# Optimization experiments

Hardware: AMD Instinct MI355X
Metric: run time of the kernel (lower is better)

Reference implementation:

```python
"""Bidirectional hybrid encoder layer: parallel mLSTM and gated-DeltaNet mixers with Griffin-style sigmoid-gated merge.

Inputs : x (BATCH, SEQ, D_MODEL) float32 plus per-layer parameters stacked on a leading DEPTH axis.
Output : (BATCH, SEQ, D_MODEL) = final RMSNorm of the residual stream after DEPTH layers.

Per layer:
  h   = RMSNorm(x)
  P   = h @ W_in   (one combined projection; columns split among mLSTM q/k/v/o/i/f,
                    DeltaNet qkv/z/a/b and the two branch gates)
  y_m = bidirectional chunkwise mLSTM (fwd + bwd scans, own i/f gates per direction)
  y_d = centred short conv -> bidirectional chunked gated delta rule (own decay/beta per direction)
  x   = x + (sig(g_m) * (y_m @ W_bm) + sig(g_d) * (y_d @ W_bd)) @ W_out
  x   = x + relu(RMSNorm(x) @ W1)^2 @ W2
"""
import math
import jax, jax.numpy as jnp
from jax import lax
import numpy as np

D_MODEL = 2048
BATCH = 8
SEQ = 2048
DEPTH = 1

N_DIR = 2
N_BRANCH = 2
MLSTM_HEADS = 4
MLSTM_V_DIM = 256
MLSTM_QK_DIM = 128
MLSTM_W = MLSTM_HEADS * MLSTM_V_DIM
MLSTM_QK_W = MLSTM_HEADS * MLSTM_QK_DIM
MLSTM_CHUNK = 64
DELTA_HEADS = 8
DELTA_HEAD_DIM = 128
DELTA_W = DELTA_HEADS * DELTA_HEAD_DIM
DELTA_CONV = 5
DELTA_CHUNK = 64
D_FF = 4 * D_MODEL
RMS_EPS = 1e-6
L2_EPS = 1e-6
IN_SPLITS = (MLSTM_QK_W, MLSTM_QK_W, MLSTM_W, MLSTM_W,
             N_DIR * MLSTM_HEADS, N_DIR * MLSTM_HEADS,
             3 * DELTA_W, DELTA_W, N_DIR * DELTA_HEADS, N_DIR * DELTA_HEADS,
             N_BRANCH * D_MODEL)
D_IN = sum(IN_SPLITS)


def _rms_norm(x, g):
    xf = x.astype(jnp.float32)
    y = xf * lax.rsqrt(jnp.mean(xf * xf, axis=-1, keepdims=True) + RMS_EPS)
    return (y * g.astype(jnp.float32)).astype(x.dtype)


def _heads(t, n):
    b, s, w = t.shape
    return t.reshape(b, s, n, w // n).transpose(0, 2, 1, 3)


def _merge_heads(t):
    b, n, s, d = t.shape
    return t.transpose(0, 2, 1, 3).reshape(b, s, n * d)


def _dir_heads(t, n):
    b, s, _ = t.shape
    return t.astype(jnp.float32).reshape(b, s, N_DIR, n).transpose(2, 0, 3, 1)


def _flip(t):
    return jnp.flip(t, axis=2)


def _to_chunks(t, size):
    s = t.shape[2]
    t = t.reshape(t.shape[:2] + (s // size, size) + t.shape[3:])
    return jnp.moveaxis(t, 2, 0)


def _from_chunks(t):
    t = jnp.moveaxis(t, 0, 2)
    return t.reshape(t.shape[:2] + (t.shape[2] * t.shape[3],) + t.shape[4:])


def _l2_normalize(t):
    return t * lax.rsqrt(jnp.sum(t * t, axis=-1, keepdims=True) + L2_EPS)


def _mlstm_chunk_scan(q, k, v, i_pre, logf):
    """Stabilised mLSTM, chunkwise-parallel, one direction.
    q, k: (B,H,S,DK) (k pre-scaled), v: (B,H,S,DV), i_pre / logf: (B,H,S) float32.
    State carried across chunks: C~ (B,H,DK,DV), n~ (B,H,DK), m (B,H), with C = C~ * exp(m).
    Output h_t = C_t q_t / max(|n_t . q_t|, 1), computed as C~q / max(|n~q|, exp(-m_t))."""
    b_, h_, s_, dk = q.shape
    dv = v.shape[-1]
    L = MLSTM_CHUNK
    qc, kc, vc, ic, fc = (_to_chunks(t, L) for t in (q, k, v, i_pre, logf))
    causal = jnp.tril(jnp.ones((L, L), dtype=bool))

    def step(carry, inp):
        c_st, n_st, m_st = carry
        qj, kj, vj, ij, fj = inp
        bcum = jnp.cumsum(fj, axis=-1)
        log_intra = jnp.where(causal, bcum[..., :, None] - bcum[..., None, :] + ij[..., None, :], -jnp.inf)
        log_inter = bcum + m_st[..., None]
        m_row = jnp.maximum(log_inter, jnp.max(log_intra, axis=-1))
        w_intra = jnp.exp(log_intra - m_row[..., None])
        w_inter = jnp.exp(log_inter - m_row)
        scores = jnp.einsum('bhld,bhsd->bhls', qj, kj) * w_intra
        num = (jnp.einsum('bhls,bhsv->bhlv', scores, vj)
               + w_inter[..., None] * jnp.einsum('bhld,bhdv->bhlv', qj, c_st))
        den = jnp.sum(scores, axis=-1) + w_inter * jnp.einsum('bhld,bhd->bhl', qj, n_st)
        h_out = num / jnp.maximum(jnp.abs(den), jnp.exp(-m_row))[..., None]
        b_last = bcum[..., -1]
        log_state = b_last[..., None] - bcum + ij
        m_new = jnp.maximum(b_last + m_st, jnp.max(log_state, axis=-1))
        w_state = jnp.exp(log_state - m_new[..., None])
        decay = jnp.exp(b_last + m_st - m_new)
        c_new = decay[..., None, None] * c_st + jnp.einsum('bhs,bhsd,bhsv->bhdv', w_state, kj, vj)
        n_new = decay[..., None] * n_st + jnp.einsum('bhs,bhsd->bhd', w_state, kj)
        return (c_new, n_new, m_new), h_out

    carry0 = (jnp.zeros((b_, h_, dk, dv), q.dtype),
              jnp.zeros((b_, h_, dk), q.dtype),
              jnp.full((b_, h_), -jnp.inf, q.dtype))
    _, h_all = lax.scan(step, carry0, (qc, kc, vc, ic, fc))
    return _from_chunks(h_all)


def _gated_delta_chunk_scan(q, k, v, g, beta):
    """Chunked gated delta rule, one direction.
    S_t = exp(g_t) (I - beta_t k_t k_t^T) S_{t-1} + beta_t k_t v_t^T ; o_t = S_t^T q_t.
    q, k: (B,H,S,DK) l2-normalised (q pre-scaled), v: (B,H,S,DV), g (log decay), beta: (B,H,S).
    Within a chunk the WY factors U = T(beta V), W = T(beta K exp(G)) use
    T = (I + strict_lower(diag(beta) K K^T * Gamma))^{-1}, applied by unit lower triangular solve."""
    b_, h_, s_, dk = q.shape
    dv = v.shape[-1]
    L = DELTA_CHUNK
    qc, kc, vc, gc, bc = (_to_chunks(t, L) for t in (q, k, v, g, beta))
    gc = jnp.cumsum(gc, axis=-1)
    lower = jnp.tril(jnp.ones((L, L), dtype=bool))
    strict = jnp.tril(jnp.ones((L, L), dtype=bool), -1)
    gamma = jnp.exp(jnp.where(lower, gc[..., :, None] - gc[..., None, :], -jnp.inf))
    kb = kc * bc[..., None]
    a_mat = jnp.where(strict, jnp.einsum('nbhid,nbhjd->nbhij', kb, kc) * gamma, 0.0) + jnp.eye(L, dtype=q.dtype)
    u = lax.linalg.triangular_solve(a_mat, vc * bc[..., None], left_side=True, lower=True, unit_diagonal=True)
    w = lax.linalg.triangular_solve(a_mat, kb * jnp.exp(gc)[..., None], left_side=True, lower=True, unit_diagonal=True)
    attn = jnp.einsum('nbhid,nbhjd->nbhij', qc, kc) * gamma
    qg = qc * jnp.exp(gc)[..., None]
    g_last = gc[..., -1]
    kd = kc * jnp.exp(g_last[..., None] - gc)[..., None]

    def step(state, inp):
        qg_c, kd_c, u_c, w_c, attn_c, gl = inp
        v_new = u_c - jnp.einsum('bhld,bhdv->bhlv', w_c, state)
        o = jnp.einsum('bhld,bhdv->bhlv', qg_c, state) + jnp.einsum('bhls,bhsv->bhlv', attn_c, v_new)
        state = jnp.exp(gl)[..., None, None] * state + jnp.einsum('bhld,bhlv->bhdv', kd_c, v_new)
        return state, o

    s0 = jnp.zeros((b_, h_, dk, dv), q.dtype)
    _, o_all = lax.scan(step, s0, (qg, kd, u, w, attn, g_last))
    return _from_chunks(o_all)


def _mlstm_mixer(q, k, v, o_pre, i_pre, f_pre, i_bias, f_bias, norm_g):
    f32 = jnp.float32
    qh = _heads(q, MLSTM_HEADS).astype(f32)
    kh = _heads(k, MLSTM_HEADS).astype(f32) * (MLSTM_QK_DIM ** -0.5)
    vh = _heads(v, MLSTM_HEADS).astype(f32)
    ig = _dir_heads(i_pre, MLSTM_HEADS) + i_bias.astype(f32)[:, None, :, None]
    lf = jax.nn.log_sigmoid(_dir_heads(f_pre, MLSTM_HEADS) + f_bias.astype(f32)[:, None, :, None])
    h_fwd = _mlstm_chunk_scan(qh, kh, vh, ig[0], lf[0])
    h_bwd = _flip(_mlstm_chunk_scan(_flip(qh), _flip(kh), _flip(vh), _flip(ig[1]), _flip(lf[1])))
    h = h_fwd + h_bwd
    h = h * lax.rsqrt(jnp.mean(h * h, axis=-1, keepdims=True) + RMS_EPS)
    h = h * norm_g.astype(f32).reshape(MLSTM_HEADS, 1, MLSTM_V_DIM)
    return (jax.nn.sigmoid(o_pre.astype(f32)) * _merge_heads(h)).astype(q.dtype)


def _gated_deltanet_mixer(qkv, z, a_pre, b_pre, conv_w, a_log, dt_bias, norm_g):
    f32 = jnp.float32
    ch = qkv.shape[-1]
    pad = DELTA_CONV // 2
    qkv = lax.conv_general_dilated(qkv, conv_w[:, None, :], window_strides=(1,), padding=[(pad, pad)],
                                   dimension_numbers=('NWC', 'WIO', 'NWC'), feature_group_count=ch)
    qkv = jax.nn.silu(qkv)
    q, k, v = jnp.split(qkv, 3, axis=-1)
    qh = _l2_normalize(_heads(q, DELTA_HEADS).astype(f32)) * (DELTA_HEAD_DIM ** -0.5)
    kh = _l2_normalize(_heads(k, DELTA_HEADS).astype(f32))
    vh = _heads(v, DELTA_HEADS).astype(f32)
    a = _dir_heads(a_pre, DELTA_HEADS) + dt_bias.astype(f32)[:, None, :, None]
    g = -jnp.exp(a_log.astype(f32))[:, None, :, None] * jax.nn.softplus(a)
    beta = jax.nn.sigmoid(_dir_heads(b_pre, DELTA_HEADS))
    o_fwd = _gated_delta_chunk_scan(qh, kh, vh, g[0], beta[0])
    o_bwd = _flip(_gated_delta_chunk_scan(_flip(qh), _flip(kh), _flip(vh), _flip(g[1]), _flip(beta[1])))
    o = o_fwd + o_bwd
    o = o * lax.rsqrt(jnp.mean(o * o, axis=-1, keepdims=True) + RMS_EPS) * norm_g.astype(f32)
    return (_merge_heads(o) * jax.nn.silu(z.astype(f32))).astype(z.dtype)


def setup_inputs(seed: int = 0) -> dict:
    key = jax.random.key(seed)
    ks = jax.random.split(key, 20)
    f32 = jnp.float32

    def dense(k, fan_in, fan_out):
        return jax.random.normal(k, (DEPTH, fan_in, fan_out), f32) * (fan_in ** -0.5)

    def gain(k, n):
        return 1.0 + 0.02 * jax.random.normal(k, (DEPTH, n), f32)

    dt = jnp.exp(jax.random.uniform(ks[8], (DEPTH, N_DIR, DELTA_HEADS), f32, math.log(1e-3), math.log(1e-1)))
    return {
        "x": jax.random.normal(ks[0], (BATCH, SEQ, D_MODEL), f32),
        "norm1_g": gain(ks[1], D_MODEL),
        "w_in": dense(ks[2], D_MODEL, D_IN),
        "mlstm_i_bias": 0.1 * jax.random.normal(ks[3], (DEPTH, N_DIR, MLSTM_HEADS), f32),
        "mlstm_f_bias": jax.random.uniform(ks[4], (DEPTH, N_DIR, MLSTM_HEADS), f32, 3.0, 6.0),
        "mlstm_norm_g": gain(ks[5], MLSTM_W),
        "delta_conv_w": jax.random.normal(ks[6], (DEPTH, DELTA_CONV, 3 * DELTA_W), f32) * (DELTA_CONV ** -0.5),
        "delta_a_log": jnp.log(jax.random.uniform(ks[7], (DEPTH, N_DIR, DELTA_HEADS), f32, 1.0, 16.0)),
        "delta_dt_bias": dt + jnp.log(-jnp.expm1(-dt)),
        "delta_norm_g": gain(ks[9], DELTA_HEAD_DIM),
        "w_branch_m": dense(ks[10], MLSTM_W, D_MODEL),
        "w_branch_d": dense(ks[11], DELTA_W, D_MODEL),
        "w_out": dense(ks[12], D_MODEL, D_MODEL),
        "norm2_g": gain(ks[13], D_MODEL),
        "w_ff1": dense(ks[14], D_MODEL, D_FF),
        "w_ff2": dense(ks[15], D_FF, D_MODEL),
        "norm_f_g": 1.0 + 0.02 * jax.random.normal(ks[16], (D_MODEL,), f32),
    }


def reference(x, norm1_g, w_in, mlstm_i_bias, mlstm_f_bias, mlstm_norm_g, delta_conv_w, delta_a_log,
              delta_dt_bias, delta_norm_g, w_branch_m, w_branch_d, w_out, norm2_g, w_ff1, w_ff2, norm_f_g):
    split_points = np.cumsum(IN_SPLITS)[:-1].tolist()
    for l in range(DEPTH):
        h = _rms_norm(x, norm1_g[l])
        proj = h @ w_in[l]
        (m_q, m_k, m_v, m_o, m_i, m_f, d_qkv, d_z, d_a, d_b, gates) = jnp.split(proj, split_points, axis=-1)
        y_m = _mlstm_mixer(m_q, m_k, m_v, m_o, m_i, m_f, mlstm_i_bias[l], mlstm_f_bias[l], mlstm_norm_g[l])
        y_d = _gated_deltanet_mixer(d_qkv, d_z, d_a, d_b, delta_conv_w[l], delta_a_log[l], delta_dt_bias[l],
                                    delta_norm_g[l])
        g_m, g_d = jnp.split(gates, 2, axis=-1)
        mixed = jax.nn.sigmoid(g_m) * (y_m @ w_branch_m[l]) + jax.nn.sigmoid(g_d) * (y_d @ w_branch_d[l])
        x = x + mixed @ w_out[l]
        h = _rms_norm(x, norm2_g[l])
        x = x + jnp.square(jax.nn.relu(h @ w_ff1[l])) @ w_ff2[l]
    return _rms_norm(x, norm_f_g)
```

## Files before the change

kernel.hip:

```cpp
#include <hip/hip_runtime.h>
#include <cstdio>
#include <cstdint>

#ifndef MK_N_LAUNCHES
#define MK_N_LAUNCHES 1
#endif
constexpr int MROWS = 16384;
namespace pg8 {
#define PG8_LAS __attribute__((address_space(3)))
typedef unsigned short bf16_t;
typedef short bf16x8 __attribute__((ext_vector_type(8)));
typedef float f32x4 __attribute__((ext_vector_type(4)));
typedef unsigned u32x4 __attribute__((ext_vector_type(4)));
constexpr int BM = 256, BK = 64, HALF = 128, HTB = HALF * BK * 2  , STAGE_BYTES = 8 * HTB, NXCD = 8, WGM = 8;

__host__ __device__ __forceinline__ int lds_byte(int r, int c) { const int st = (r >> 4) * 2 + (c >> 5), rr = r & 15, cc = c & 31, ob = rr * 64 + cc * 2; return st * 1024 + (ob ^ (((ob >> 9) & 1) << 5)); }
__host__ __device__ __forceinline__ void stage_rc(int b, int& R, int& C) { const int st = b / 1024, sb = b % 1024, swz = sb ^ (((sb >> 9) & 1) << 5); R = (st >> 1) * 16 + swz / 64; C = (st & 1) * 32 + (swz % 64) / 2; }
__host__ __device__ __forceinline__ int perm32(int rho) { const int n = rho >> 4, i = rho & 15; return 8 * (i >> 2) + 4 * n + (i & 3); }

struct Unit { int pm, pn; };
struct Gemm { const bf16_t* A; const bf16_t* Bt; int M, N, K; };

struct StaticOrder {
    int nM, nN, nwg, G, c;
    __host__ __device__ void init(int M, int N, int G_, int c_) { nM = M / BM; nN = N / BM; nwg = nM * nN; G = G_; c = c_; }
    __host__ __device__ bool next(int i, Unit& u) const {
        const long L = (long)i * G + c; if (L >= nwg) return false;
        int wgid = (int)L; { const int q = nwg / NXCD, r = nwg % NXCD, xcd = wgid % NXCD, off = wgid / NXCD; wgid = (xcd < r ? xcd * (q + 1) : r * (q + 1) + (xcd - r) * q) + off; }
        const int nig = WGM * nN, gid = wgid / nig, fm = gid * WGM, gsz = (nM - fm) < WGM ? (nM - fm) : WGM;
        u.pm = fm + ((wgid % nig) % gsz); u.pn = (wgid % nig) / gsz; return true;
    }
    __device__ __forceinline__ void a_ready(const Unit&) const {}
    __device__ __forceinline__ void done(const Unit&) const {}
};

__device__ __forceinline__ unsigned cvt_pk_bf16(float lo, float hi) { unsigned r; asm volatile("v_cvt_pk_bf16_f32 %0, %1, %2" : "=v"(r) : "v"(lo), "v"(hi)); return r; }
typedef float f32x2 __attribute__((ext_vector_type(2)));
typedef unsigned u32x2 __attribute__((ext_vector_type(2)));
__device__ __forceinline__ float bf_lo(unsigned w) { return __uint_as_float(w << 16); }
__device__ __forceinline__ float bf_hi(unsigned w) { return __uint_as_float(w & 0xffff0000u); }
__device__ __forceinline__ float fsigmoid(float x) { return __builtin_amdgcn_rcpf(1.0f + __expf(-x)); }

struct EpiProj {
    static constexpr bool PERM = true, AFTER_DRAIN = false;
    bf16_t* P; float* gates;
    __device__ __forceinline__ void operator()(const f32x4 (&acc)[2][2][4][2], const Unit& u, int wr, int wc, int fr, int fq) const {
        const int row0 = u.pm * BM + wr * 64 + fr;
        if (u.pn < 44) {
            bf16_t* base = P + (size_t)u.pn * ((size_t)MROWS * 256) + wc * 32 + 8 * fq;
#pragma unroll
            for (int ai = 0; ai < 2; ++ai)
#pragma unroll
                for (int m = 0; m < 4; ++m) { bf16_t* rowp = base + (size_t)(row0 + ai * HALF + m * 16) * 256;
#pragma unroll
                    for (int bj = 0; bj < 2; ++bj) { const f32x4 v0 = acc[ai][bj][m][0], v1 = acc[ai][bj][m][1];
                        u32x4 w; w.x = cvt_pk_bf16(v0[0], v0[1]); w.y = cvt_pk_bf16(v0[2], v0[3]); w.z = cvt_pk_bf16(v1[0], v1[1]); w.w = cvt_pk_bf16(v1[2], v1[3]);
                        *(u32x4*)(rowp + bj * HALF) = w; } }
        } else if (wc < 2) {
#pragma unroll
            for (int ai = 0; ai < 2; ++ai)
#pragma unroll
                for (int m = 0; m < 4; ++m) { float* rp = gates + (size_t)(row0 + ai * HALF + m * 16) * 64 + wc * 32 + 8 * fq;
                    *(f32x4*)rp = acc[ai][0][m][0]; *(f32x4*)(rp + 4) = acc[ai][0][m][1]; }
        }
    }
};

struct EpiBranch {
    static constexpr bool PERM = true, AFTER_DRAIN = false;
    const bf16_t* G; bf16_t* O;
    __device__ __forceinline__ void operator()(const f32x4 (&acc)[2][2][4][2], const Unit& u, int wr, int wc, int fr, int fq) const {
        const int br = u.pn >> 3, pn = u.pn & 7, pm = u.pm & 63;
        const int row0 = pm * BM + wr * 64 + fr, cl = wc * 32 + 8 * fq;
        const bf16_t* gbase = G + (size_t)(28 + 8 * br + pn) * ((size_t)MROWS * 256) + cl;
        bf16_t* obase = O + pn * 256 + cl;
#pragma unroll
        for (int ai = 0; ai < 2; ++ai)
#pragma unroll
            for (int m = 0; m < 4; ++m) { const size_t r = (size_t)(row0 + ai * HALF + m * 16);
#pragma unroll
                for (int bj = 0; bj < 2; ++bj) {
                    const u32x4 gv = *(const u32x4*)(gbase + r * 256 + bj * HALF);
                    const f32x4 a0 = acc[ai][bj][m][0], a1 = acc[ai][bj][m][1];
                    float v[8];
                    v[0] = a0[0] * fsigmoid(bf_lo(gv.x)); v[1] = a0[1] * fsigmoid(bf_hi(gv.x)); v[2] = a0[2] * fsigmoid(bf_lo(gv.y)); v[3] = a0[3] * fsigmoid(bf_hi(gv.y));
                    v[4] = a1[0] * fsigmoid(bf_lo(gv.z)); v[5] = a1[1] * fsigmoid(bf_hi(gv.z)); v[6] = a1[2] * fsigmoid(bf_lo(gv.w)); v[7] = a1[3] * fsigmoid(bf_hi(gv.w));
                    bf16_t* op = obase + r * 2048 + bj * HALF;
                    if (br) { const u32x4 pv = *(const u32x4*)op;
                        v[0] += bf_lo(pv.x); v[1] += bf_hi(pv.x); v[2] += bf_lo(pv.y); v[3] += bf_hi(pv.y); v[4] += bf_lo(pv.z); v[5] += bf_hi(pv.z); v[6] += bf_lo(pv.w); v[7] += bf_hi(pv.w); }
                    u32x4 w; w.x = cvt_pk_bf16(v[0], v[1]); w.y = cvt_pk_bf16(v[2], v[3]); w.z = cvt_pk_bf16(v[4], v[5]); w.w = cvt_pk_bf16(v[6], v[7]);
                    *(u32x4*)op = w; } }
    }
};
struct BranchOrder {
    StaticOrder so;
    __host__ __device__ void init(int G_, int c_) { so.init(MROWS, 2048, G_, c_); }
    __host__ __device__ bool next(int i, Unit& u) const { Unit t; if (!so.next(i >> 1, t)) return false; const int br = i & 1; u.pm = t.pm + 64 * br; u.pn = t.pn + 8 * br; return true; }
    __device__ __forceinline__ void a_ready(const Unit&) const {}
    __device__ __forceinline__ void done(const Unit&) const {}
};

struct EpiResid {
    static constexpr bool PERM = false, AFTER_DRAIN = false;
    const float* base; float* out; int ldc;
    __device__ __forceinline__ void operator()(const f32x4 (&acc)[2][2][4][2], const Unit& u, int wr, int wc, int fr, int fq) const {
        const int col0 = u.pn * BM + wc * 32 + 4 * fq;
#pragma unroll
        for (int ai = 0; ai < 2; ++ai)
#pragma unroll
            for (int m = 0; m < 4; ++m) { const size_t off = (size_t)(u.pm * BM + ai * HALF + wr * 64 + m * 16 + fr) * ldc + col0;
#pragma unroll
                for (int bj = 0; bj < 2; ++bj)
#pragma unroll
                    for (int n = 0; n < 2; ++n) { const f32x4 bs = *(const f32x4*)(base + off + bj * HALF + n * 16); *(f32x4*)(out + off + bj * HALF + n * 16) = bs + acc[ai][bj][m][n]; } }
    }
};

struct EpiRelu2 {
    static constexpr bool PERM = true, AFTER_DRAIN = false;
    bf16_t* O; int ldc;
    __device__ __forceinline__ void operator()(const f32x4 (&acc)[2][2][4][2], const Unit& u, int wr, int wc, int fr, int fq) const {
        const int row0 = u.pm * BM + wr * 64 + fr, col0 = u.pn * BM + wc * 32 + 8 * fq;
#pragma unroll
        for (int ai = 0; ai < 2; ++ai)
#pragma unroll
            for (int m = 0; m < 4; ++m) { bf16_t* rowp = O + (size_t)(row0 + ai * HALF + m * 16) * ldc + col0;
#pragma unroll
                for (int bj = 0; bj < 2; ++bj) { f32x4 v0 = acc[ai][bj][m][0], v1 = acc[ai][bj][m][1];
#pragma unroll
                    for (int e = 0; e < 4; ++e) { const float a = fmaxf(v0[e], 0.f), b = fmaxf(v1[e], 0.f); v0[e] = a * a; v1[e] = b * b; }
                    u32x4 w; w.x = cvt_pk_bf16(v0[0], v0[1]); w.y = cvt_pk_bf16(v0[2], v0[3]); w.z = cvt_pk_bf16(v1[0], v1[1]); w.w = cvt_pk_bf16(v1[2], v1[3]);
                    *(u32x4*)(rowp + bj * HALF) = w; } }
    }
};
template <class Epi, class Sched, bool ALIGN_EPI = false, bool SP2 = false>
__device__ __forceinline__ void gemm_phase(PG8_LAS unsigned char* lds, const Gemm g, const Sched& S, const Epi& E) {
    const int tid = threadIdx.x, wid = __builtin_amdgcn_readfirstlane(tid >> 6), lane = tid & 63, wr = wid >> 2, wc = wid & 3, fr = lane & 15, fq = lane >> 4;
    const int K = g.K, nt = K / BK;
    unsigned voffA[2], voffB[2];
#pragma unroll
    for (int i = 0; i < 2; ++i) { int R, C; stage_rc(tid * 16 + i * 8192, R, C); const int Rb = Epi::PERM ? ((R & ~31) + perm32(R & 31)) : R;
        voffA[i] = (unsigned)(R * K + C) * 2u; voffB[i] = (unsigned)(Rb * K + C) * 2u; }
    const size_t kstep = (size_t)(BK * 2);
    const size_t hstep = (size_t)HALF * K * 2;
    const size_t tstep = 2 * hstep;
    const unsigned ldsw = (unsigned)wid * 1024u;
    const int aoff = lds_byte(wr * 64 + fr, fq * 8), boff = lds_byte(wc * 32 + fr, fq * 8);
#define PG8_SA(b, h) (((b) * 2 + (h)) * HTB)
#define PG8_SB(b, h) ((4 + (b) * 2 + (h)) * HTB)
#define PG8_STAGE(bufoff, gbase, voff) do { _Pragma("unroll") for (int _i = 0; _i < 2; ++_i) \
        __builtin_amdgcn_global_load_lds((const unsigned*)((const char*)(gbase) + (voff)[_i]), (PG8_LAS unsigned*)(lds + (bufoff) + ldsw + _i * 8192), 16, 0, 0); } while (0)
#define PG8_LDA(dst, b, h) do { _Pragma("unroll") for (int m = 0; m < 4; ++m) _Pragma("unroll") for (int k = 0; k < 2; ++k) dst[m][k] = *(const PG8_LAS bf16x8*)(lds + PG8_SA(b, h) + aoff + m * 2048 + k * 1024); } while (0)
#define PG8_LDB(dst, b, h) do { _Pragma("unroll") for (int n = 0; n < 2; ++n) _Pragma("unroll") for (int k = 0; k < 2; ++k) dst[n][k] = *(const PG8_LAS bf16x8*)(lds + PG8_SB(b, h) + boff + n * 2048 + k * 1024); } while (0)
#define PG8_MMA(ai, bj, At, Bt) do { __builtin_amdgcn_s_setprio(1); _Pragma("unroll") for (int m = 0; m < 4; ++m) _Pragma("unroll") for (int n = 0; n < 2; ++n) _Pragma("unroll") for (int k = 0; k < 2; ++k) \
        acc[ai][bj][m][n] = __builtin_amdgcn_mfma_f32_16x16x32_bf16(Bt[n][k], At[m][k], acc[ai][bj][m][n], 0, 0, 0); __builtin_amdgcn_s_setprio(0); } while (0)
#define PG8_WAIT_V(n) asm volatile("s_waitcnt vmcnt(" #n ")" ::: "memory")
#define PG8_WAIT_L(n) asm volatile("s_waitcnt lgkmcnt(" #n ")" ::: "memory")
#define PG8_BAR __builtin_amdgcn_s_barrier()
#define PG8_SCHED __builtin_amdgcn_sched_barrier(0)
    Unit cur, nxt; int ui = 0;
    if (!S.next(0, cur)) return;
    f32x4 acc[2][2][4][2];
#pragma unroll
    for (int a = 0; a < 2; ++a)
#pragma unroll
        for (int b = 0; b < 2; ++b)
#pragma unroll
            for (int m = 0; m < 4; ++m)
#pragma unroll
                for (int n = 0; n < 2; ++n) acc[a][b][m][n] = (f32x4){0.f, 0.f, 0.f, 0.f};
    bf16x8 At[4][2], B0[2][2], B1[2][2];
    const char* cA = (const char*)g.A + (size_t)cur.pm * tstep; const char* cB = (const char*)g.Bt + (size_t)cur.pn * tstep;
    S.a_ready(cur);
    if constexpr (SP2) {
        PG8_STAGE(PG8_SB(0, 0), cB, voffB); PG8_STAGE(PG8_SB(0, 1), cB + hstep, voffB); PG8_STAGE(PG8_SA(0, 0), cA, voffA); PG8_STAGE(PG8_SA(0, 1), cA + hstep, voffA);
        if (wr == 1) PG8_BAR;
        PG8_WAIT_V(2); PG8_BAR;
        PG8_STAGE(PG8_SB(1, 0), cB + kstep, voffB); PG8_STAGE(PG8_SA(1, 0), cA + kstep, voffA); PG8_STAGE(PG8_SB(1, 1), cB + hstep + kstep, voffB);
        PG8_WAIT_V(6); PG8_BAR;
    } else {
        PG8_STAGE(PG8_SB(0, 0), cB, voffB); PG8_STAGE(PG8_SA(0, 0), cA, voffA); PG8_STAGE(PG8_SB(0, 1), cB + hstep, voffB); PG8_STAGE(PG8_SA(0, 1), cA + hstep, voffA);
        if (wr == 1) PG8_BAR;
        PG8_WAIT_V(4); PG8_BAR;
        PG8_STAGE(PG8_SB(1, 0), cB + kstep, voffB); PG8_STAGE(PG8_SA(1, 0), cA + kstep, voffA); PG8_STAGE(PG8_SB(1, 1), cB + hstep + kstep, voffB);
        PG8_WAIT_V(6); PG8_BAR;
    }
    for (;;) {
        const bool has_next = S.next(ui + 1, nxt);
        const char* nA = has_next ? (const char*)g.A + (size_t)nxt.pm * tstep : cA; const char* nB = has_next ? (const char*)g.Bt + (size_t)nxt.pn * tstep : cB;
        for (int t = 0; t < nt; t += 2) {
            const bool last = (t == nt - 2);
            const char* a1 = cA + (size_t)(t + 1) * kstep;
            const char* a2 = last ? nA : cA + (size_t)(t + 2) * kstep; const char* b2 = last ? nB : cB + (size_t)(t + 2) * kstep;
            const char* a3 = a2 + kstep; const char* b3 = b2 + kstep;
            if (last && has_next) S.a_ready(nxt);
            if constexpr (SP2) {
            PG8_LDB(B0, 0, 0); PG8_LDB(B1, 0, 1); PG8_SCHED; PG8_LDA(At, 0, 0); PG8_STAGE(PG8_SA(1, 1), a1 + hstep, voffA);
            PG8_WAIT_V(8); PG8_WAIT_L(0); PG8_BAR; PG8_MMA(0, 0, At, B0); PG8_MMA(0, 1, At, B1); PG8_BAR; PG8_SCHED;
            PG8_LDA(At, 0, 1); PG8_STAGE(PG8_SB(0, 0), b2, voffB); PG8_STAGE(PG8_SB(0, 1), b2 + hstep, voffB); PG8_STAGE(PG8_SA(0, 0), a2, voffA);
            PG8_WAIT_V(8); PG8_WAIT_L(0); PG8_BAR; PG8_MMA(1, 0, At, B0); PG8_MMA(1, 1, At, B1); PG8_BAR; PG8_SCHED;
            PG8_LDB(B0, 1, 0); PG8_LDB(B1, 1, 1); PG8_SCHED; PG8_LDA(At, 1, 0); PG8_STAGE(PG8_SA(0, 1), a2 + hstep, voffA);
            PG8_WAIT_V(8); PG8_WAIT_L(0); PG8_BAR; PG8_MMA(0, 0, At, B0); PG8_MMA(0, 1, At, B1); PG8_BAR; PG8_SCHED;
            PG8_LDA(At, 1, 1); PG8_STAGE(PG8_SB(1, 0), b3, voffB); PG8_STAGE(PG8_SB(1, 1), b3 + hstep, voffB); PG8_STAGE(PG8_SA(1, 0), a3, voffA);
            PG8_WAIT_V(8); PG8_WAIT_L(0); PG8_BAR; PG8_MMA(1, 0, At, B0); PG8_MMA(1, 1, At, B1); PG8_BAR; PG8_SCHED;
            } else {
            PG8_LDB(B0, 0, 0); PG8_SCHED; PG8_LDA(At, 0, 0); PG8_STAGE(PG8_SA(1, 1), a1 + hstep, voffA);
            PG8_WAIT_L(8); PG8_BAR; PG8_WAIT_L(0); PG8_MMA(0, 0, At, B0); PG8_BAR; PG8_SCHED;
            PG8_LDB(B1, 0, 1); PG8_STAGE(PG8_SB(0, 0), b2, voffB);
            PG8_BAR; PG8_WAIT_L(0); PG8_MMA(0, 1, At, B1); PG8_BAR;
            PG8_LDA(At, 0, 1); PG8_STAGE(PG8_SA(0, 0), a2, voffA);
            PG8_BAR; PG8_WAIT_L(0); PG8_MMA(1, 0, At, B0); PG8_BAR; PG8_SCHED;
            PG8_STAGE(PG8_SB(0, 1), b2 + hstep, voffB);
            PG8_WAIT_V(6); PG8_BAR; PG8_MMA(1, 1, At, B1); PG8_BAR;
            PG8_LDB(B0, 1, 0); PG8_SCHED; PG8_LDA(At, 1, 0); PG8_STAGE(PG8_SA(0, 1), a2 + hstep, voffA);
            PG8_WAIT_L(8); PG8_BAR; PG8_WAIT_L(0); PG8_MMA(0, 0, At, B0); PG8_BAR; PG8_SCHED;
            PG8_LDB(B1, 1, 1); PG8_STAGE(PG8_SB(1, 0), b3, voffB);
            PG8_BAR; PG8_WAIT_L(0); PG8_MMA(0, 1, At, B1); PG8_BAR;
            PG8_LDA(At, 1, 1); PG8_STAGE(PG8_SA(1, 0), a3, voffA);
            PG8_BAR; PG8_WAIT_L(0); PG8_MMA(1, 0, At, B0); PG8_BAR; PG8_SCHED;
            PG8_STAGE(PG8_SB(1, 1), b3 + hstep, voffB);
            PG8_WAIT_V(6); PG8_BAR; PG8_MMA(1, 1, At, B1); PG8_BAR;
            }
        }
        if constexpr (ALIGN_EPI) { if (wr == 0) PG8_BAR; }
        if constexpr (!Epi::AFTER_DRAIN) { E(acc, cur, wr, wc, fr, fq); S.done(cur); }
        if (!has_next) break;
#pragma unroll
        for (int a = 0; a < 2; ++a)
#pragma unroll
            for (int b = 0; b < 2; ++b)
#pragma unroll
                for (int m = 0; m < 4; ++m)
#pragma unroll
                    for (int n = 0; n < 2; ++n) acc[a][b][m][n] = (f32x4){0.f, 0.f, 0.f, 0.f};
        cur = nxt; cA = nA; cB = nB; ++ui;
        if constexpr (ALIGN_EPI) { if (wr == 1) PG8_BAR; }
    }
    PG8_WAIT_V(0);
    if constexpr (!ALIGN_EPI) { if (wr == 0) PG8_BAR; }
    PG8_BAR;
    if constexpr (Epi::AFTER_DRAIN) { E.fused(acc, cur, wr, wc, fr, fq, lds, wid, lane); S.done(cur); }
#undef PG8_SA
#undef PG8_SB
#undef PG8_STAGE
#undef PG8_LDA
#undef PG8_LDB
#undef PG8_MMA
#undef PG8_WAIT_V
#undef PG8_WAIT_L
#undef PG8_BAR
#undef PG8_SCHED
}
}
constexpr int NWAVES = 8;
constexpr int N_LAUNCHES = MK_N_LAUNCHES;
constexpr int PER_PHASE = 11;
constexpr int SEQ = 2048, DM = 2048, DFF = 8192, NPROJ_IN = 11312, NPROJ_PAD = 11520;
constexpr float RMS_EPS = 1e-6f;
constexpr size_t MiB = 1u << 20;
constexpr size_t BLK = (size_t)MROWS * 256;
constexpr size_t WS_CTL = 0, CTL_ZERO_BYTES = 1 * MiB;
constexpr size_t WS_GATES = 1 * MiB, WS_WBM = 5 * MiB, WS_WBD = 9 * MiB, WS_WOUT = 13 * MiB, WS_PROJ = 21 * MiB, WS_WIN = 373 * MiB, WS_XN = 418 * MiB;
constexpr size_t WS_DQ = 373 * MiB, WS_DK = 405 * MiB, WS_DV = 437 * MiB;
constexpr size_t WS_HM = 117 * MiB, WS_ODF = 181 * MiB, WS_ODB = 469 * MiB;
constexpr size_t WS_YM = 21 * MiB, WS_YD = 53 * MiB, WS_MIX = 373 * MiB;
constexpr size_t WS_XN2 = 437 * MiB, WS_W1T = 21 * MiB, WS_W2T = 53 * MiB, WS_HFF = 117 * MiB, WS_END = 501 * MiB;
constexpr int CW_BAR = 4096;
constexpr int LDS_BYTES = 163840;
constexpr int MISC_OFF = LDS_BYTES - 256;

#define GAS __attribute__((address_space(1)))
#define LAS __attribute__((address_space(3)))
typedef unsigned short bf16;
typedef unsigned v4u __attribute__((ext_vector_type(4)));
typedef unsigned v2u __attribute__((ext_vector_type(2)));
typedef float f32x4 __attribute__((ext_vector_type(4)));
typedef short bf16x8 __attribute__((ext_vector_type(8)));
typedef GAS unsigned gu32;
#define RLX_AGENT __ATOMIC_RELAXED, __HIP_MEMORY_SCOPE_AGENT
#define LDS_WAIT() asm volatile("s_waitcnt lgkmcnt(0)" ::: "memory")
#define VM_WAIT() asm volatile("s_waitcnt vmcnt(0)" ::: "memory")
__device__ __forceinline__ unsigned f2bf(float f) { unsigned u = __builtin_bit_cast(unsigned, f); return (u + 0x7fffu + ((u >> 16) & 1u)) >> 16; }
__device__ __forceinline__ unsigned pk2(float lo, float hi) { return f2bf(lo) | (f2bf(hi) << 16); }
__device__ __forceinline__ float bflo(unsigned w) { return __uint_as_float(w << 16); }
__device__ __forceinline__ float bfhi(unsigned w) { return __uint_as_float(w & 0xffff0000u); }
__device__ __forceinline__ float bfel(const v4u& v, int i) { const unsigned w = v[i >> 1]; return (i & 1) ? bfhi(w) : bflo(w); }
#define MFMA16(a, b, c) __builtin_amdgcn_mfma_f32_16x16x32_bf16((a), (b), (c), 0, 0, 0)
__device__ __forceinline__ bf16x8 ldfrag(const LAS unsigned char* p) { return *(const LAS bf16x8*)p; }
__device__ __forceinline__ void st8(LAS unsigned char* p, const f32x4& v) { v2u w; w.x = pk2(v[0], v[1]); w.y = pk2(v[2], v[3]); *(LAS v2u*)p = w; }
#define XB_TMO      128
#define XB_XCNT(j)  (256  + 64 * (j))
#define XB_XSUB(j)  (1280 + 64 * (j))
#define XB_XGEN(j)  (2304 + 64 * (j))
#define XB_TOP      3328
#define XB_TOPGEN   3392
#define XCD_BAR_WORDS 3456
#define XB_SPIN_CAP (1u << 18)

__device__ __forceinline__ unsigned xb_ld(unsigned* p)              { return __hip_atomic_load(p, __ATOMIC_RELAXED, __HIP_MEMORY_SCOPE_AGENT); }
__device__ __forceinline__ unsigned xb_add(unsigned* p, unsigned v) { return __hip_atomic_fetch_add(p, v, __ATOMIC_RELAXED, __HIP_MEMORY_SCOPE_AGENT); }
__device__ __forceinline__ unsigned xb_xcc_id() { return (unsigned)__builtin_amdgcn_s_getreg((3 << 11) | 20) & 0xFu; }
#define XB_SPIN(cond, bar) do { unsigned _sp = 0; while (cond) { __builtin_amdgcn_s_sleep(1); \
    if ((++_sp & 255u) == 0u) { if (xb_ld(&(bar)[XB_TMO])) break; if (_sp > XB_SPIN_CAP) { atomicAdd(&(bar)[XB_TMO], 1u); break; } } } } while (0)

struct XcdBarrier {
    unsigned* bar; unsigned x;
    volatile LAS unsigned* st;
};

__device__ __forceinline__ XcdBarrier xcd_barrier_post(unsigned* bar, volatile LAS unsigned* st) {
    XcdBarrier b; b.bar = bar; b.x = xb_xcc_id(); b.st = st;
    if (threadIdx.x == 0) (void)xb_add(&bar[XB_XCNT(b.x)], 1u);
    return b;
}
__device__ __forceinline__ void xcd_barrier_complete(unsigned* bar, unsigned x, unsigned& nloc, unsigned& nx) {
    const unsigned G = gridDim.x * gridDim.y * gridDim.z;
    unsigned sum, cnt, mine, sp = 0u;
    for (;;) {
        sum = 0u; cnt = 0u; mine = 0u;
#pragma unroll
        for (unsigned j = 0; j < 16; ++j) { const unsigned c = xb_ld(&bar[XB_XCNT(j)]); sum += c; cnt += (c > 0u) ? 1u : 0u; mine = (j == x) ? c : mine; }
        if (sum == G) break;
        __builtin_amdgcn_s_sleep(1);
        if ((++sp & 255u) == 0u) { if (xb_ld(&bar[XB_TMO])) break; if (sp > XB_SPIN_CAP) { atomicAdd(&bar[XB_TMO], 1u); break; } }
    }
    nloc = mine > 0u ? mine : 1u; nx = cnt > 0u ? cnt : 1u;
}

__device__ __forceinline__ void xcd_barrier(const XcdBarrier& b) {
    asm volatile("s_waitcnt vmcnt(0)" ::: "memory");
    __syncthreads();
    if (threadIdx.x == 0) {
        unsigned* bar = b.bar;
        __builtin_amdgcn_s_waitcnt(0);
        unsigned nloc = b.st[0], nx = b.st[1];
        if (nloc == 0u) { xcd_barrier_complete(bar, b.x, nloc, nx); b.st[0] = nloc; b.st[1] = nx; }
        const unsigned old = xb_add(&bar[XB_XSUB(b.x)], 1u);
        const unsigned gen = old / nloc;
        if (old + 1u == (gen + 1u) * nloc) {
            __builtin_amdgcn_fence(__ATOMIC_RELEASE, "agent");
            asm volatile("s_waitcnt vmcnt(0)" ::: "memory");
            const unsigned og = xb_add(&bar[XB_TOP], 1u);
            const unsigned tg = og / nx;
            if (og + 1u == (tg + 1u) * nx) xb_add(&bar[XB_TOPGEN], 1u);
            else XB_SPIN(xb_ld(&bar[XB_TOPGEN]) == tg, bar);
            __builtin_amdgcn_fence(__ATOMIC_ACQUIRE, "agent");
            xb_add(&bar[XB_XGEN(b.x)], 1u);
            asm volatile("s_waitcnt vmcnt(0)" ::: "memory");
        } else {
            XB_SPIN(xb_ld(&bar[XB_XGEN(b.x)]) == gen, bar);
            __builtin_amdgcn_fence(__ATOMIC_ACQUIRE, "agent");
            asm volatile("s_waitcnt vmcnt(0)" ::: "memory");
        }
    }
    __syncthreads();
}
struct Frame {
    LAS unsigned char* lds;
    volatile LAS unsigned* MISC;
    gu32* ctl;
    int tid, lane, wave;
    int vcu, G;
    float* out;
    unsigned char* ws;
};
__device__ __forceinline__ float wave_sum(float v) {
#pragma unroll
    for (int o = 1; o < 64; o <<= 1) v += __shfl_xor(v, o);
    return v;
}
__device__ __forceinline__ int win_map(int n) {
    if (n < 3072) return n;
    if (n < 3088) return 11264 + (n - 3072);
    if (n < 7184) return n - 16;
    if (n < 7216) return 11264 + 16 + (n - 7184);
    return n - 48;
}
__device__ __forceinline__ void tr_item(const float* W, int K, int N, bf16* WT, LAS float* scr, int item, int lane, bool remap) {
    const int nblk = (N + 31) / 32, kb = item / nblk, nb = item % nblk, k0 = 64 * kb, n0 = 32 * nb;
    const int nn = n0 + (lane & 31); const bool okc = nn < N;
#pragma unroll 8
    for (int i = 0; i < 32; ++i) { const int kk = 2 * i + (lane >> 5); scr[kk * 33 + (lane & 31)] = okc ? W[(size_t)(k0 + kk) * N + nn] : 0.f; }
    LDS_WAIT(); asm volatile("" ::: "memory");
    const int c = lane & 7;
#pragma unroll
    for (int j = 0; j < 4; ++j) { const int n = (lane >> 3) + 8 * j; const LAS float* s = scr + (8 * c) * 33 + n;
        v4u o; o.x = pk2(s[0 * 33], s[1 * 33]); o.y = pk2(s[2 * 33], s[3 * 33]); o.z = pk2(s[4 * 33], s[5 * 33]); o.w = pk2(s[6 * 33], s[7 * 33]);
        if (n0 + n < N) { const int row = remap ? win_map(n0 + n) : (n0 + n); *(v4u*)(WT + (size_t)row * K + k0 + 8 * c) = o; } }
    LDS_WAIT(); asm volatile("" ::: "memory");
}
__device__ __forceinline__ void rms_row_bf16(int lane, const float* xrow, const float* g, bf16* orow) {
    const f32x4* xr = (const f32x4*)xrow + lane; const f32x4* gr = (const f32x4*)g + lane;
    f32x4 v[8]; float s = 0.f;
#pragma unroll
    for (int j = 0; j < 8; ++j) { v[j] = xr[64 * j]; s += (v[j].x * v[j].x + v[j].y * v[j].y) + (v[j].z * v[j].z + v[j].w * v[j].w); }
    const float r = 1.0f / sqrtf(wave_sum(s) * (1.f / 2048.f) + RMS_EPS);
    v2u* o8 = (v2u*)orow + lane;
#pragma unroll
    for (int j = 0; j < 8; ++j) { const f32x4 gg = gr[64 * j]; v2u w; w.x = pk2(v[j].x * r * gg.x, v[j].y * r * gg.y); w.y = pk2(v[j].z * r * gg.z, v[j].w * r * gg.w); o8[64 * j] = w; }
}
__device__ __forceinline__ void rms_row_f32(int lane, const float* xrow, const float* g, float* orow) {
    const f32x4* xr = (const f32x4*)xrow + lane; const f32x4* gr = (const f32x4*)g + lane;
    f32x4 v[8]; float s = 0.f;
#pragma unroll
    for (int j = 0; j < 8; ++j) { v[j] = xr[64 * j]; s += (v[j].x * v[j].x + v[j].y * v[j].y) + (v[j].z * v[j].z + v[j].w * v[j].w); }
    const float r = 1.0f / sqrtf(wave_sum(s) * (1.f / 2048.f) + RMS_EPS);
    f32x4* o = (f32x4*)orow + lane;
#pragma unroll
    for (int j = 0; j < 8; ++j) { const f32x4 gg = gr[64 * j]; o[64 * j] = (v[j] * r) * gg; }
}

__device__ __forceinline__ void p0_prologue(Frame& F, const float* x, const float* n1g, const float* w_in, const float* w_bm, const float* w_bd, const float* w_out) {
    LAS float* scr = (LAS float*)(F.lds + F.wave * 16384);
    const int gw = F.vcu * NWAVES + F.wave, NGW = F.G * NWAVES;
    bf16* WIN = (bf16*)(F.ws + WS_WIN); bf16* WBM = (bf16*)(F.ws + WS_WBM); bf16* WBD = (bf16*)(F.ws + WS_WBD); bf16* WOUT = (bf16*)(F.ws + WS_WOUT); bf16* XN = (bf16*)(F.ws + WS_XN);
    constexpr int I_IN = (DM / 64) * ((NPROJ_IN + 31) / 32), I_B = (1024 / 64) * (DM / 32), I_O = (DM / 64) * (DM / 32);
    constexpr int NITEMS = I_IN + 2 * I_B + I_O;
    for (int it = gw; it < NITEMS; it += NGW) {
        int r = it;
        if (r < I_IN) { tr_item(w_in, DM, NPROJ_IN, WIN, scr, r, F.lane, true); continue; } r -= I_IN;
        if (r < I_B) { tr_item(w_bm, 1024, DM, WBM, scr, r, F.lane, false); continue; } r -= I_B;
        if (r < I_B) { tr_item(w_bd, 1024, DM, WBD, scr, r, F.lane, false); continue; } r -= I_B;
        tr_item(w_out, DM, DM, WOUT, scr, r, F.lane, false);
    }
    { v4u* z = (v4u*)(WIN + (size_t)(11264 + 48) * DM); const int nz = (NPROJ_PAD - 11264 - 48) * DM / 8;
      for (int i = gw * 64 + F.lane; i < nz; i += NGW * 64) z[i] = (v4u){0u, 0u, 0u, 0u}; }
    for (int m = gw; m < MROWS; m += NGW) rms_row_bf16(F.lane, x + (size_t)m * DM, n1g, XN + (size_t)m * DM);
}

__device__ __forceinline__ void p2_conv(Frame& F, const float* convw) {
    const int gw = F.vcu * NWAVES + F.wave, NGW = F.G * NWAVES, lane = F.lane;
    const bf16* PROJ = (const bf16*)(F.ws + WS_PROJ);
    bf16* DQ = (bf16*)(F.ws + WS_DQ); bf16* DK = (bf16*)(F.ws + WS_DK); bf16* DV = (bf16*)(F.ws + WS_DV);
    constexpr int NIT = 24 * (MROWS / 8);
    for (int it = gw; it < NIT; it += NGW) {
        const int gI = it % 24, tb8 = it / 24, m0 = tb8 * 8, b = m0 >> 11, t0 = m0 & 2047;
        const int c0 = gI * 128;
        const bf16* src = PROJ + (size_t)(12 + (c0 >> 8)) * BLK + (c0 & 255) + 2 * lane;
        float x0[12], x1[12];
#pragma unroll
        for (int i = 0; i < 12; ++i) { const int tp = t0 - 2 + i; unsigned wv = 0u;
            if (tp >= 0 && tp < SEQ) wv = *(const unsigned*)(src + (size_t)(b * SEQ + tp) * 256);
            x0[i] = bflo(wv); x1[i] = bfhi(wv); }
        float cw0[5], cw1[5];
#pragma unroll
        for (int i = 0; i < 5; ++i) { const float* cp = convw + (size_t)i * 3072 + c0 + 2 * lane; cw0[i] = cp[0]; cw1[i] = cp[1]; }
        bf16* dst = (gI < 8 ? DQ : (gI < 16 ? DK : DV)) + (size_t)m0 * 1024 + (c0 & 1023) + 2 * lane;
#pragma unroll
        for (int o = 0; o < 8; ++o) {
            float y0 = 0.f, y1 = 0.f;
#pragma unroll
            for (int i = 0; i < 5; ++i) { y0 += cw0[i] * x0[o + i]; y1 += cw1[i] * x1[o + i]; }
            float s0 = y0 / (1.0f + expf(-y0)), s1 = y1 / (1.0f + expf(-y1));
            if (gI < 16) { const float ss = wave_sum(s0 * s0 + s1 * s1); float r = 1.0f / sqrtf(ss + 1e-6f); if (gI < 8) r *= 0.08838834764831845f; s0 *= r; s1 *= r; }
            *(unsigned*)(dst + (size_t)o * 1024) = pk2(s0, s1);
        }
    }
}

constexpr int ML_QP = 0, ML_KS = 25600, ML_VS = 43008, ML_KWT = 60416, ML_VC = 78848, ML_VC_BYTES = 57600, ML_VEC = 136448;
constexpr float ML_SCALE = 0.08838834764831845f;
__device__ __forceinline__ void mlstm_unit(Frame& F, int unit, const float* m_ib, const float* m_fb) {
    const int tid = F.tid, lane = F.lane, w = F.wave, fr = lane & 15, fq = lane >> 4;
    const int half = unit & 1, dir = (unit >> 1) & 1, h = (unit >> 2) & 3, b = unit >> 4;
    LAS unsigned char* L = F.lds;
    LAS float* vec = (LAS float*)(L + ML_VEC);
    for (int i = tid; i < ML_VC_BYTES / 16; i += 512) ((LAS v4u*)(L + ML_VC))[i] = (v4u){0u, 0u, 0u, 0u};
    __syncthreads();
    if (tid < 32) ((LAS unsigned*)(L + ML_VC + 128 * 400))[tid] = 0x3f803f80u;
    f32x4 accS[9];
#pragma unroll
    for (int t = 0; t < 9; ++t) accS[t] = (f32x4){0.f, 0.f, 0.f, 0.f};
    float m_st = -1e30f;
    const bf16* PROJ = (const bf16*)(F.ws + WS_PROJ);
    const float* GATES = (const float*)(F.ws + WS_GATES);
    const bf16* Qg = PROJ + (size_t)(h >> 1) * BLK + (h & 1) * 128;
    const bf16* Kg = PROJ + (size_t)(2 + (h >> 1)) * BLK + (h & 1) * 128;
    const bf16* Vg = PROJ + (size_t)(4 + h) * BLK + half * 128;
    bf16* Hout = (bf16*)(F.ws + WS_HM) + (size_t)dir * MROWS * 1024 + h * 256 + half * 128;
    const float ib = m_ib[dir * 4 + h], fb = m_fb[dir * 4 + h];
    const int sr = tid >> 4, sc = tid & 15;
    for (int j = 0; j < 32; ++j) {
        v4u q[2], k[2], v[2];
#pragma unroll
        for (int p = 0; p < 2; ++p) { const int tt = j * 64 + sr + 32 * p, t = dir ? (SEQ - 1 - tt) : tt; const size_t mrow = (size_t)(b * SEQ + t);
            q[p] = *(const v4u*)(Qg + mrow * 256 + sc * 8); k[p] = *(const v4u*)(Kg + mrow * 256 + sc * 8); v[p] = *(const v4u*)(Vg + mrow * 256 + sc * 8); }
        if (w == 0) {
            const int tt = j * 64 + lane, t = dir ? (SEQ - 1 - tt) : tt; const size_t mrow = (size_t)(b * SEQ + t);
            const float ig = GATES[mrow * 64 + dir * 4 + h] + ib;
            const float fp = GATES[mrow * 64 + 8 + dir * 4 + h] + fb;
            const float lf = fp >= 0.f ? -log1pf(expf(-fp)) : fp - log1pf(expf(fp));
            float bc = lf;
#pragma unroll
            for (int o = 1; o < 64; o <<= 1) { const float t2 = __shfl_up(bc, o); if (lane >= o) bc += t2; }
            const float a = ig - bc;
            float am = a;
#pragma unroll
            for (int o = 1; o < 64; o <<= 1) { const float t2 = __shfl_up(am, o); if (lane >= o) am = fmaxf(am, t2); }
            const float Ml = fmaxf(m_st, am);
            const float M63 = __shfl(Ml, 63), bl = __shfl(bc, 63);
            vec[lane] = a; vec[64 + lane] = Ml; vec[128 + lane] = expf(-(bc + Ml)); vec[192 + lane] = expf(m_st - Ml) * ML_SCALE; vec[256 + lane] = expf(a - M63);
            if (lane == 0) vec[320] = expf(m_st - M63);
            m_st = bl + M63;
        }
#pragma unroll
        for (int p = 0; p < 2; ++p) { const int r = sr + 32 * p;
            *(LAS v4u*)(L + ML_QP + r * 400 + 128 + sc * 16) = q[p]; *(LAS v4u*)(L + ML_KS + r * 272 + sc * 16) = k[p]; *(LAS v4u*)(L + ML_VS + r * 272 + sc * 16) = v[p]; }
        __syncthreads();
        {
            const int s = tid & 63; const float ws = vec[256 + s];
#pragma unroll
            for (int p = 0; p < 2; ++p) { const int c = (tid >> 6) + 8 * p;
                const v4u kk = *(const LAS v4u*)(L + ML_KS + s * 272 + c * 16), vv = *(const LAS v4u*)(L + ML_VS + s * 272 + c * 16);
#pragma unroll
                for (int i = 0; i < 8; ++i) {
                    *(LAS unsigned short*)(L + ML_KWT + (c * 8 + i) * 144 + s * 2) = (unsigned short)f2bf(bfel(kk, i) * ws);
                    const unsigned wv = vv[i >> 1]; *(LAS unsigned short*)(L + ML_VC + (c * 8 + i) * 400 + s * 2) = (unsigned short)((i & 1) ? (wv >> 16) : (wv & 0xffffu)); } }
        }
        __syncthreads();
        {
            const int lt = w & 3, l = lt * 16 + fr; const float Ml = vec[64 + l];
#pragma unroll
            for (int s2 = 0; s2 < 2; ++s2) { const int st = (w >> 2) * 2 + s2;
                f32x4 acc = (f32x4){0.f, 0.f, 0.f, 0.f};
                if (st <= lt) {
#pragma unroll
                    for (int ks = 0; ks < 4; ++ks) acc = MFMA16(ldfrag(L + ML_KS + (st * 16 + fr) * 272 + ks * 64 + fq * 16), ldfrag(L + ML_QP + l * 400 + 128 + ks * 64 + fq * 16), acc); }
                f32x4 pv;
#pragma unroll
                for (int r = 0; r < 4; ++r) { const int s = st * 16 + 4 * fq + r; pv[r] = (s <= l) ? acc[r] * ML_SCALE * expf(fminf(vec[s] - Ml, 0.f)) : 0.f; }
                st8(L + ML_QP + l * 400 + (st * 16 + 4 * fq) * 2, pv); }
        }
        __syncthreads();
        {
            const int lt = w & 3, dq = w >> 2, l = lt * 16 + fr;
            f32x4 aPV[5], aQC[5];
#pragma unroll
            for (int t = 0; t < 5; ++t) { aPV[t] = (f32x4){0.f, 0.f, 0.f, 0.f}; aQC[t] = (f32x4){0.f, 0.f, 0.f, 0.f}; }
            bf16x8 bq[6];
#pragma unroll
            for (int ks = 0; ks < 6; ++ks) bq[ks] = ldfrag(L + ML_QP + l * 400 + ks * 64 + fq * 16);
#pragma unroll
            for (int t = 0; t < 5; ++t) { const int tile = (t < 4) ? (dq * 4 + t) : 8;
#pragma unroll
                for (int ks = 0; ks < 6; ++ks) { const bf16x8 a = ldfrag(L + ML_VC + (tile * 16 + fr) * 400 + ks * 64 + fq * 16);
                    if (ks < 2) aPV[t] = MFMA16(a, bq[ks], aPV[t]); else aQC[t] = MFMA16(a, bq[ks], aQC[t]); } }
            const float wi = vec[192 + l], eml = vec[128 + l];
            float den = aPV[4][0] + wi * aQC[4][0];
            den = __shfl(den, fr);
            const float inv = 1.0f / fmaxf(fabsf(den), eml);
            const int tt = j * 64 + l, t = dir ? (SEQ - 1 - tt) : tt; const size_t mrow = (size_t)(b * SEQ + t);
#pragma unroll
            for (int t4 = 0; t4 < 4; ++t4) { const f32x4 nv = (aPV[t4] + aQC[t4] * wi) * inv; v2u o; o.x = pk2(nv[0], nv[1]); o.y = pk2(nv[2], nv[3]);
                *(v2u*)(Hout + mrow * 1024 + (dq * 4 + t4) * 16 + 4 * fq) = o; }
        }
        {
            const float decay = vec[320];
            bf16x8 ak[2];
#pragma unroll
            for (int ks = 0; ks < 2; ++ks) ak[ks] = ldfrag(L + ML_KWT + (w * 16 + fr) * 144 + ks * 64 + fq * 16);
#pragma unroll
            for (int t = 0; t < 9; ++t) { accS[t] = accS[t] * decay;
#pragma unroll
                for (int ks = 0; ks < 2; ++ks) accS[t] = MFMA16(ak[ks], ldfrag(L + ML_VC + (t * 16 + fr) * 400 + ks * 64 + fq * 16), accS[t]); }
        }
        __syncthreads();
#pragma unroll
        for (int t = 0; t < 9; ++t) st8(L + ML_VC + (t * 16 + fr) * 400 + 128 + (w * 16 + 4 * fq) * 2, accS[t]);
    }
    __syncthreads();
}

constexpr int DN_ST = 0, DN_QS = 34816, DN_AT = 52224, DN_KDT = 61440, DN_VBT = 79872, DN_KBT = 98304, DN_KS = 116736, DN_VS = 134144, DN_VEC = 151552;
constexpr int DN_PA = DN_KS, DN_PT = DN_KS + 9216, DN_XA = DN_KS + 18432, DN_WL = DN_KBT;
__device__ __forceinline__ void delta_unit(Frame& F, int unit, const float* d_alog, const float* d_dtb) {
    const int tid = F.tid, lane = F.lane, w = F.wave, fr = lane & 15, fq = lane >> 4;
    const int dir = unit & 1, h = (unit >> 1) & 7, b = unit >> 4;
    LAS unsigned char* L = F.lds;
    LAS float* vec = (LAS float*)(L + DN_VEC);
    for (int i = tid; i < 34816 / 16; i += 512) ((LAS v4u*)(L + DN_ST))[i] = (v4u){0u, 0u, 0u, 0u};
    f32x4 accS[8];
#pragma unroll
    for (int t = 0; t < 8; ++t) accS[t] = (f32x4){0.f, 0.f, 0.f, 0.f};
    const float* GATES = (const float*)(F.ws + WS_GATES);
    const bf16* Qg = (const bf16*)(F.ws + WS_DQ) + h * 128; const bf16* Kg = (const bf16*)(F.ws + WS_DK) + h * 128; const bf16* Vg = (const bf16*)(F.ws + WS_DV) + h * 128;
    bf16* Oout = (bf16*)(F.ws + (dir ? WS_ODB : WS_ODF)) + h * 128;
    const float Aexp = expf(d_alog[dir * 8 + h]), dtb = d_dtb[dir * 8 + h];
    const int sr = tid >> 4, sc = tid & 15;
    const int tb = w & 3, ta0 = (w >> 2) * 2;
    for (int j = 0; j < 32; ++j) {
        v4u q[2], k[2], v[2];
#pragma unroll
        for (int p = 0; p < 2; ++p) { const int tt = j * 64 + sr + 32 * p, t = dir ? (SEQ - 1 - tt) : tt; const size_t mrow = (size_t)(b * SEQ + t);
            q[p] = *(const v4u*)(Qg + mrow * 1024 + sc * 8); k[p] = *(const v4u*)(Kg + mrow * 1024 + sc * 8); v[p] = *(const v4u*)(Vg + mrow * 1024 + sc * 8); }
        if (w == 0) {
            const int tt = j * 64 + lane, t = dir ? (SEQ - 1 - tt) : tt; const size_t mrow = (size_t)(b * SEQ + t);
            const float ap = GATES[mrow * 64 + 16 + dir * 8 + h] + dtb, bp = GATES[mrow * 64 + 32 + dir * 8 + h];
            const float sp = ap > 0.f ? ap + log1pf(expf(-ap)) : log1pf(expf(ap));
            const float g = -Aexp * sp, beta = 1.0f / (1.0f + expf(-bp));
            float gc = g;
#pragma unroll
            for (int o = 1; o < 64; o <<= 1) { const float t2 = __shfl_up(gc, o); if (lane >= o) gc += t2; }
            const float gl = __shfl(gc, 63);
            vec[lane] = gc; vec[64 + lane] = beta; vec[128 + lane] = expf(gc); vec[192 + lane] = expf(gl - gc);
            if (lane == 0) vec[256] = expf(gl);
        }
#pragma unroll
        for (int p = 0; p < 2; ++p) { const int r = sr + 32 * p;
            *(LAS v4u*)(L + DN_QS + r * 272 + sc * 16) = q[p]; *(LAS v4u*)(L + DN_KS + r * 272 + sc * 16) = k[p]; *(LAS v4u*)(L + DN_VS + r * 272 + sc * 16) = v[p]; }
        __syncthreads();
        {
            const int s = tid & 63; const float bs = vec[64 + s], fkd = vec[192 + s], fkb = bs * vec[128 + s];
#pragma unroll
            for (int p = 0; p < 2; ++p) { const int c = (tid >> 6) + 8 * p;
                const v4u kk = *(const LAS v4u*)(L + DN_KS + s * 272 + c * 16), vv = *(const LAS v4u*)(L + DN_VS + s * 272 + c * 16);
#pragma unroll
                for (int i = 0; i < 8; ++i) { const float kf = bfel(kk, i), vf = bfel(vv, i); const int ro = (c * 8 + i) * 144 + s * 2;
                    *(LAS unsigned short*)(L + DN_KDT + ro) = (unsigned short)f2bf(kf * fkd);
                    *(LAS unsigned short*)(L + DN_KBT + ro) = (unsigned short)f2bf(kf * fkb);
                    *(LAS unsigned short*)(L + DN_VBT + ro) = (unsigned short)f2bf(vf * bs); } }
        }
        __syncthreads();
        f32x4 accX[2];
        {
            f32x4 aKK[2], aQK[2];
#pragma unroll
            for (int x = 0; x < 2; ++x) { aKK[x] = (f32x4){0.f, 0.f, 0.f, 0.f}; aQK[x] = (f32x4){0.f, 0.f, 0.f, 0.f}; }
#pragma unroll
            for (int ks = 0; ks < 4; ++ks) {
                const bf16x8 kb = ldfrag(L + DN_KS + (tb * 16 + fr) * 272 + ks * 64 + fq * 16), qb = ldfrag(L + DN_QS + (tb * 16 + fr) * 272 + ks * 64 + fq * 16);
#pragma unroll
                for (int x = 0; x < 2; ++x) { const bf16x8 ka = ldfrag(L + DN_KS + ((ta0 + x) * 16 + fr) * 272 + ks * 64 + fq * 16);
                    aKK[x] = MFMA16(ka, kb, aKK[x]); aQK[x] = MFMA16(ka, qb, aQK[x]); } }
            __syncthreads();
            const int bI = tb * 16 + fr; const float gcb = vec[bI], betab = vec[64 + bI];
#pragma unroll
            for (int x = 0; x < 2; ++x) { const int a0 = (ta0 + x) * 16 + 4 * fq;
                f32x4 vat, vna, vnt, vxa;
#pragma unroll
                for (int r = 0; r < 4; ++r) { const int aI = a0 + r; const float gca = vec[aI], betaa = vec[64 + aI];
                    vat[r] = (aI <= bI) ? aQK[x][r] * expf(fminf(gcb - gca, 0.f)) : 0.f;
                    vna[r] = (aI < bI) ? -betab * aKK[x][r] * expf(fminf(gcb - gca, 0.f)) : 0.f;
                    vnt[r] = (bI < aI) ? -betaa * aKK[x][r] * expf(fminf(gca - gcb, 0.f)) : 0.f;
                    vxa[r] = vna[r] + ((aI == bI) ? 1.0f : 0.f); }
                accX[x] = vxa;
                st8(L + DN_AT + bI * 144 + a0 * 2, vat); st8(L + DN_PA + bI * 144 + a0 * 2, vna); st8(L + DN_PT + bI * 144 + a0 * 2, vnt); st8(L + DN_XA + bI * 144 + a0 * 2, vxa); }
        }
        __syncthreads();
        for (int kk = 1; kk <= 6; ++kk) {
            f32x4 aPA[2], aPT[2];
#pragma unroll
            for (int x = 0; x < 2; ++x) { aPA[x] = (f32x4){0.f, 0.f, 0.f, 0.f}; aPT[x] = (f32x4){0.f, 0.f, 0.f, 0.f}; }
#pragma unroll
            for (int ks = 0; ks < 2; ++ks) {
                const int ko = ks * 64 + fq * 16;
                const bf16x8 pa_b = ldfrag(L + DN_PA + (tb * 16 + fr) * 144 + ko), pt_b = ldfrag(L + DN_PT + (tb * 16 + fr) * 144 + ko), xa_b = ldfrag(L + DN_XA + (tb * 16 + fr) * 144 + ko);
#pragma unroll
                for (int x = 0; x < 2; ++x) {
                    const bf16x8 pt_a = ldfrag(L + DN_PT + ((ta0 + x) * 16 + fr) * 144 + ko), pa_a = ldfrag(L + DN_PA + ((ta0 + x) * 16 + fr) * 144 + ko);
                    if (kk >= 2) accX[x] = MFMA16(pt_a, xa_b, accX[x]);
                    if (kk <= 5) { aPA[x] = MFMA16(pt_a, pa_b, aPA[x]); aPT[x] = MFMA16(pa_a, pt_b, aPT[x]); } } }
            __syncthreads();
            const int bI = tb * 16 + fr;
#pragma unroll
            for (int x = 0; x < 2; ++x) { const int a0 = (ta0 + x) * 16 + 4 * fq;
                if (kk >= 2) st8(L + DN_XA + bI * 144 + a0 * 2, accX[x]);
                if (kk <= 5) { st8(L + DN_PA + bI * 144 + a0 * 2, aPA[x]); st8(L + DN_PT + bI * 144 + a0 * 2, aPT[x]); } }
            __syncthreads();
        }
        f32x4 accU[4];
        {
            f32x4 accW[4];
#pragma unroll
            for (int lt = 0; lt < 4; ++lt) { accU[lt] = (f32x4){0.f, 0.f, 0.f, 0.f}; accW[lt] = (f32x4){0.f, 0.f, 0.f, 0.f}; }
#pragma unroll
            for (int ks = 0; ks < 2; ++ks) { const int ko = ks * 64 + fq * 16;
                const bf16x8 vb = ldfrag(L + DN_VBT + (w * 16 + fr) * 144 + ko), kb = ldfrag(L + DN_KBT + (w * 16 + fr) * 144 + ko);
#pragma unroll
                for (int lt = 0; lt < 4; ++lt) { const bf16x8 tf = ldfrag(L + DN_XA + (lt * 16 + fr) * 144 + ko);
                    accU[lt] = MFMA16(tf, vb, accU[lt]); accW[lt] = MFMA16(kb, tf, accW[lt]); } }
            __syncthreads();
#pragma unroll
            for (int lt = 0; lt < 4; ++lt) { const f32x4 nw = -accW[lt]; st8(L + DN_WL + (lt * 16 + fr) * 272 + (w * 16 + 4 * fq) * 2, nw); }
        }
        __syncthreads();
        {
#pragma unroll
            for (int ks = 0; ks < 4; ++ks) { const int ko = ks * 64 + fq * 16;
                const bf16x8 sb = ldfrag(L + DN_ST + (w * 16 + fr) * 272 + ko);
#pragma unroll
                for (int lt = 0; lt < 4; ++lt) accU[lt] = MFMA16(ldfrag(L + DN_WL + (lt * 16 + fr) * 272 + ko), sb, accU[lt]); }
#pragma unroll
            for (int lt = 0; lt < 4; ++lt) st8(L + DN_VBT + (w * 16 + fr) * 144 + (lt * 16 + 4 * fq) * 2, accU[lt]);
        }
        __syncthreads();
        {
            const int lt = w & 3, dq = w >> 2, l = lt * 16 + fr;
            f32x4 aOA[4], aOQ[4];
#pragma unroll
            for (int t = 0; t < 4; ++t) { aOA[t] = (f32x4){0.f, 0.f, 0.f, 0.f}; aOQ[t] = (f32x4){0.f, 0.f, 0.f, 0.f}; }
#pragma unroll
            for (int ks = 0; ks < 2; ++ks) { const int ko = ks * 64 + fq * 16; const bf16x8 ab = ldfrag(L + DN_AT + l * 144 + ko);
#pragma unroll
                for (int t = 0; t < 4; ++t) aOA[t] = MFMA16(ldfrag(L + DN_VBT + ((dq * 4 + t) * 16 + fr) * 144 + ko), ab, aOA[t]); }
#pragma unroll
            for (int ks = 0; ks < 4; ++ks) { const int ko = ks * 64 + fq * 16; const bf16x8 qb = ldfrag(L + DN_QS + l * 272 + ko);
#pragma unroll
                for (int t = 0; t < 4; ++t) aOQ[t] = MFMA16(ldfrag(L + DN_ST + ((dq * 4 + t) * 16 + fr) * 272 + ko), qb, aOQ[t]); }
            const float egl_l = vec[128 + l];
            const int tt = j * 64 + l, t = dir ? (SEQ - 1 - tt) : tt; const size_t mrow = (size_t)(b * SEQ + t);
#pragma unroll
            for (int t4 = 0; t4 < 4; ++t4) { const f32x4 ov = aOA[t4] + aOQ[t4] * egl_l; v2u o; o.x = pk2(ov[0], ov[1]); o.y = pk2(ov[2], ov[3]);
                *(v2u*)(Oout + mrow * 1024 + (dq * 4 + t4) * 16 + 4 * fq) = o; }
            const float egl = vec[256];
            bf16x8 ak[2];
#pragma unroll
            for (int ks = 0; ks < 2; ++ks) ak[ks] = ldfrag(L + DN_KDT + (w * 16 + fr) * 144 + ks * 64 + fq * 16);
#pragma unroll
            for (int t8 = 0; t8 < 8; ++t8) { accS[t8] = accS[t8] * egl;
#pragma unroll
                for (int ks = 0; ks < 2; ++ks) accS[t8] = MFMA16(ak[ks], ldfrag(L + DN_VBT + (t8 * 16 + fr) * 144 + ks * 64 + fq * 16), accS[t8]); }
        }
        __syncthreads();
#pragma unroll
        for (int t8 = 0; t8 < 8; ++t8) st8(L + DN_ST + (t8 * 16 + fr) * 272 + (w * 16 + 4 * fq) * 2, accS[t8]);
    }
    __syncthreads();
}

__device__ __forceinline__ void p4_combine(Frame& F, const float* m_ng, const float* d_ng) {
    const int gw = F.vcu * NWAVES + F.wave, NGW = F.G * NWAVES, lane = F.lane;
    const bf16* PROJ = (const bf16*)(F.ws + WS_PROJ);
    const bf16* HMf = (const bf16*)(F.ws + WS_HM); const bf16* HMb = HMf + (size_t)MROWS * 1024;
    const bf16* ODf = (const bf16*)(F.ws + WS_ODF); const bf16* ODb = (const bf16*)(F.ws + WS_ODB);
    bf16* YM = (bf16*)(F.ws + WS_YM); bf16* YD = (bf16*)(F.ws + WS_YD);
    for (int m = gw; m < MROWS; m += NGW) {
        v2u hf[4], hb[4], mo[4]; unsigned of[8], ob[8], dz[8];
#pragma unroll
        for (int h = 0; h < 4; ++h) { hf[h] = *(const v2u*)(HMf + (size_t)m * 1024 + h * 256 + 4 * lane); hb[h] = *(const v2u*)(HMb + (size_t)m * 1024 + h * 256 + 4 * lane);
            mo[h] = *(const v2u*)(PROJ + (size_t)(8 + h) * BLK + (size_t)m * 256 + 4 * lane); }
#pragma unroll
        for (int h = 0; h < 8; ++h) { of[h] = *(const unsigned*)(ODf + (size_t)m * 1024 + h * 128 + 2 * lane); ob[h] = *(const unsigned*)(ODb + (size_t)m * 1024 + h * 128 + 2 * lane);
            dz[h] = *(const unsigned*)(PROJ + (size_t)(24 + (h >> 1)) * BLK + (size_t)m * 256 + (h & 1) * 128 + 2 * lane); }
#pragma unroll
        for (int h = 0; h < 4; ++h) {
            const float a0 = bflo(hf[h].x) + bflo(hb[h].x), a1 = bfhi(hf[h].x) + bfhi(hb[h].x), a2 = bflo(hf[h].y) + bflo(hb[h].y), a3 = bfhi(hf[h].y) + bfhi(hb[h].y);
            const float ss = wave_sum((a0 * a0 + a1 * a1) + (a2 * a2 + a3 * a3));
            const float r = 1.0f / sqrtf(ss * (1.f / 256.f) + RMS_EPS);
            const f32x4 g = *(const f32x4*)(m_ng + h * 256 + 4 * lane);
            const float o0 = bflo(mo[h].x), o1 = bfhi(mo[h].x), o2 = bflo(mo[h].y), o3 = bfhi(mo[h].y);
            v2u y; y.x = pk2(a0 * r * g.x / (1.f + expf(-o0)), a1 * r * g.y / (1.f + expf(-o1))); y.y = pk2(a2 * r * g.z / (1.f + expf(-o2)), a3 * r * g.w / (1.f + expf(-o3)));
            *(v2u*)(YM + (size_t)m * 1024 + h * 256 + 4 * lane) = y;
        }
        const float g0 = d_ng[2 * lane], g1 = d_ng[2 * lane + 1];
#pragma unroll
        for (int h = 0; h < 8; ++h) {
            const float a0 = bflo(of[h]) + bflo(ob[h]), a1 = bfhi(of[h]) + bfhi(ob[h]);
            const float ss = wave_sum(a0 * a0 + a1 * a1);
            const float r = 1.0f / sqrtf(ss * (1.f / 128.f) + RMS_EPS);
            const float z0 = bflo(dz[h]), z1 = bfhi(dz[h]);
            *(unsigned*)(YD + (size_t)m * 1024 + h * 128 + 2 * lane) = pk2(a0 * r * g0 * z0 / (1.f + expf(-z0)), a1 * r * g1 * z1 / (1.f + expf(-z1)));
        }
    }
}

__device__ __forceinline__ void p7_norm2(Frame& F, const float* n2g, const float* w_ff1, const float* w_ff2) {
    LAS float* scr = (LAS float*)(F.lds + F.wave * 16384);
    const int gw = F.vcu * NWAVES + F.wave, NGW = F.G * NWAVES;
    bf16* W1T = (bf16*)(F.ws + WS_W1T); bf16* W2T = (bf16*)(F.ws + WS_W2T); bf16* XN2 = (bf16*)(F.ws + WS_XN2);
    constexpr int I_1 = (DM / 64) * (DFF / 32), I_2 = (DFF / 64) * (DM / 32);
    for (int it = gw; it < I_1 + I_2; it += NGW) {
        if (it < I_1) tr_item(w_ff1, DM, DFF, W1T, scr, it, F.lane, false); else tr_item(w_ff2, DFF, DM, W2T, scr, it - I_1, F.lane, false);
    }
    for (int m = gw; m < MROWS; m += NGW) rms_row_bf16(F.lane, F.out + (size_t)m * DM, n2g, XN2 + (size_t)m * DM);
}
__device__ __forceinline__ void p10_final(Frame& F, const float* nfg) {
    const int gw = F.vcu * NWAVES + F.wave, NGW = F.G * NWAVES;
    for (int m = gw; m < MROWS; m += NGW) rms_row_f32(F.lane, F.out + (size_t)m * DM, nfg, F.out + (size_t)m * DM);
}
struct Args { const float* in[17]; float* out; unsigned char* ws; int ph_lo, ph_hi, li, pad; };
__global__ void __launch_bounds__(NWAVES * 64, 2) hybrid_fwd(Args args) {
    extern __shared__ __attribute__((aligned(16))) unsigned char lds[];
    Frame F;
    F.lds = (LAS unsigned char*)lds;
    F.MISC = (volatile LAS unsigned*)(F.lds + MISC_OFF);
    F.tid = threadIdx.x; F.lane = F.tid & 63; F.wave = __builtin_amdgcn_readfirstlane(F.tid >> 6);
    F.G = gridDim.x; { const int bx = blockIdx.x; F.vcu = (F.G % 8 == 0) ? (bx % 8) * (F.G / 8) + bx / 8 : bx; }
    F.ws = args.ws; F.ctl = (gu32*)(args.ws + WS_CTL);
    F.out = args.out;
    if (F.tid < 64) ((LAS unsigned*)(F.lds + MISC_OFF))[F.tid] = 0u;
    __syncthreads();
    XcdBarrier bar; bar.bar = (unsigned*)(F.ctl + CW_BAR); bar.x = 0; bar.st = nullptr;
    if (N_LAUNCHES != PER_PHASE) bar = xcd_barrier_post((unsigned*)(F.ctl + CW_BAR), F.MISC + 8);
#define GRID_BAR() do { if (N_LAUNCHES != PER_PHASE) xcd_barrier(bar); } while (0)
    const int lo = args.ph_lo, hi = args.ph_hi;
#ifndef PHASE_MASK
#define PHASE_MASK 0x7ff
#endif
#define IN(k) (((PHASE_MASK >> (k)) & 1) && lo <= (k) && (k) < hi)
#define BOTH(k) (IN(k) && IN((k) + 1))
    bf16* PROJ = (bf16*)(F.ws + WS_PROJ);

    if (IN(0)) { p0_prologue(F, args.in[0], args.in[1], args.in[2], args.in[10], args.in[11], args.in[12]); if (BOTH(0)) GRID_BAR(); }
    if (IN(1)) {
        pg8::Gemm g{(const bf16*)(F.ws + WS_XN), (const bf16*)(F.ws + WS_WIN), MROWS, NPROJ_PAD, DM}; pg8::StaticOrder S; S.init(MROWS, NPROJ_PAD, F.G, (int)blockIdx.x);
        pg8::EpiProj E{PROJ, (float*)(F.ws + WS_GATES)};
        pg8::gemm_phase<pg8::EpiProj, pg8::StaticOrder, true, true>(F.lds, g, S, E);
        if (BOTH(1)) GRID_BAR();
    }
    if (IN(2)) { p2_conv(F, args.in[6]); if (BOTH(2)) GRID_BAR(); }
    if (IN(3)) {
        const int u = F.vcu;
        if (u < 128) mlstm_unit(F, u, args.in[3], args.in[4]);
        else if (u < 256) delta_unit(F, u - 128, args.in[7], args.in[8]);
        if (BOTH(3)) GRID_BAR();
    }
    if (IN(4)) { p4_combine(F, args.in[5], args.in[9]); if (BOTH(4)) GRID_BAR(); }
    if (IN(5)) {
        pg8::Gemm g{(const bf16*)(F.ws + WS_YM), (const bf16*)(F.ws + WS_WBM), 2 * MROWS, 4096, 1024}; pg8::BranchOrder S; S.init(F.G, (int)blockIdx.x);
        pg8::EpiBranch E{PROJ, (bf16*)(F.ws + WS_MIX)};
        pg8::gemm_phase<pg8::EpiBranch, pg8::BranchOrder, true, true>(F.lds, g, S, E);
        if (BOTH(5)) GRID_BAR();
    }
    if (IN(6)) {
        pg8::Gemm g{(const bf16*)(F.ws + WS_MIX), (const bf16*)(F.ws + WS_WOUT), MROWS, DM, DM}; pg8::StaticOrder S; S.init(MROWS, DM, F.G, (int)blockIdx.x);
        pg8::EpiResid E{args.in[0], F.out, DM};
        pg8::gemm_phase<pg8::EpiResid, pg8::StaticOrder, true, true>(F.lds, g, S, E);
        if (BOTH(6)) GRID_BAR();
    }
    if (IN(7)) { p7_norm2(F, args.in[13], args.in[14], args.in[15]); if (BOTH(7)) GRID_BAR(); }
    if (IN(8)) {
        pg8::Gemm g{(const bf16*)(F.ws + WS_XN2), (const bf16*)(F.ws + WS_W1T), MROWS, DFF, DM}; pg8::StaticOrder S; S.init(MROWS, DFF, F.G, (int)blockIdx.x);
        pg8::EpiRelu2 E{(bf16*)(F.ws + WS_HFF), DFF};
        pg8::gemm_phase<pg8::EpiRelu2, pg8::StaticOrder, true, true>(F.lds, g, S, E);
        if (BOTH(8)) GRID_BAR();
    }
    if (IN(9)) {
        pg8::Gemm g{(const bf16*)(F.ws + WS_HFF), (const bf16*)(F.ws + WS_W2T), MROWS, DM, DFF}; pg8::StaticOrder S; S.init(MROWS, DM, F.G, (int)blockIdx.x);
        pg8::EpiResid E{F.out, F.out, DM};
        pg8::gemm_phase<pg8::EpiResid, pg8::StaticOrder, true, true>(F.lds, g, S, E);
        if (BOTH(9)) GRID_BAR();
    }
    if (IN(10)) { p10_final(F, args.in[16]); }
#undef IN
#undef BOTH
}

extern "C" void kernel_launch(void* const* d_in, const int* in_sizes, int n_in, void* d_out, int out_size, void* d_ws, size_t ws_size, hipStream_t stream) {
    static int grid = 0;
    if (grid == 0) {
        if (n_in != 17 || in_sizes[0] != MROWS * DM || out_size != MROWS * DM || ws_size < WS_END) {
            fprintf(stderr, "kernel_launch: unexpected problem: n_in %d, in0 %d, out %d, ws %zu (need %zu); nothing launched\n", n_in, n_in > 0 ? in_sizes[0] : -1, out_size, ws_size, (size_t)WS_END); grid = -1; return; }
        int dev = 0, cus = 0, per_cu = 0;
        if (hipGetDevice(&dev) != hipSuccess || hipDeviceGetAttribute(&cus, hipDeviceAttributeMultiprocessorCount, dev) != hipSuccess) { fprintf(stderr, "kernel_launch: device query failed\n"); grid = -1; return; }
        if (hipFuncSetAttribute((const void*)hybrid_fwd, hipFuncAttributeMaxDynamicSharedMemorySize, LDS_BYTES) != hipSuccess) { fprintf(stderr, "kernel_launch: hipFuncSetAttribute failed\n"); grid = -1; return; }
        if (hipOccupancyMaxActiveBlocksPerMultiprocessor(&per_cu, (const void*)hybrid_fwd, NWAVES * 64, LDS_BYTES) != hipSuccess || per_cu < 1)
            fprintf(stderr, "kernel_launch: note: occupancy query reports %d workgroups per CU\n", per_cu);
        (void)hipGetLastError();
        grid = cus;
    }
    if (grid < 0) return;
    if (hipMemsetAsync((char*)d_ws + WS_CTL, 0, CTL_ZERO_BYTES, stream) != hipSuccess) { fprintf(stderr, "kernel_launch: memset failed\n"); return; }
    Args a{};
    for (int i = 0; i < 17; ++i) a.in[i] = (const float*)d_in[i];
    a.out = (float*)d_out; a.ws = (unsigned char*)d_ws;
    for (int li = 0; li < N_LAUNCHES; ++li) {
        a.ph_lo = (N_LAUNCHES == PER_PHASE) ? li : 0; a.ph_hi = (N_LAUNCHES == PER_PHASE) ? li + 1 : PER_PHASE; a.li = li;
        hipLaunchKernelGGL(hybrid_fwd, dim3(grid), dim3(NWAVES * 64), LDS_BYTES, stream, a);
        const hipError_t le = hipPeekAtLastError();
        if (le != hipSuccess) { fprintf(stderr, "kernel_launch: launch %d failed: %s\n", li, hipGetErrorName(le)); break; }
    }
}
```

Measured before the change: 2.750 ms.

## Use transposed LDS reads and software-pipeline loads in the mLSTM and DeltaNet scans

Both recurrent scan units now read K/V fragments with ds_read_tr16 transposed LDS loads. This replaces the per-element scalar transpose stores and one barrier per chunk. Next-chunk Q/K/V and gate loads are prefetched into registers, with gate vectors double-buffered. The gate scans use DPP prefix sums and max instead of shuffles, with fast exp/log. The DeltaNet path is restructured into groups and adds a global scratch buffer for precomputed T tiles, which grows the workspace. Probe macros for per-phase timing and skipping a unit are also added but are off by default.

```diff
diff --git a/kernel.hip b/kernel.hip
--- a/kernel.hip
+++ b/kernel.hip
@@ -264,7 +264,7 @@
 constexpr size_t WS_DQ = 373 * MiB, WS_DK = 405 * MiB, WS_DV = 437 * MiB;
 constexpr size_t WS_HM = 117 * MiB, WS_ODF = 181 * MiB, WS_ODB = 469 * MiB;
 constexpr size_t WS_YM = 21 * MiB, WS_YD = 53 * MiB, WS_MIX = 373 * MiB;
-constexpr size_t WS_XN2 = 437 * MiB, WS_W1T = 21 * MiB, WS_W2T = 53 * MiB, WS_HFF = 117 * MiB, WS_END = 501 * MiB;
+constexpr size_t WS_XN2 = 437 * MiB, WS_W1T = 21 * MiB, WS_W2T = 53 * MiB, WS_HFF = 117 * MiB, WS_END = 509 * MiB;
 constexpr int CW_BAR = 4096;
 constexpr int LDS_BYTES = 163840;
 constexpr int MISC_OFF = LDS_BYTES - 256;
@@ -458,16 +458,35 @@
     }
 }
 
-constexpr int ML_QP = 0, ML_KS = 25600, ML_VS = 43008, ML_KWT = 60416, ML_VC = 78848, ML_VC_BYTES = 57600, ML_VEC = 136448;
+typedef short s16x4 __attribute__((ext_vector_type(4)));
+__device__ __forceinline__ bf16x8 ldfrag_tr(const LAS unsigned char* p, int RS) {
+    const s16x4 lo = __builtin_amdgcn_ds_read_tr16_b64_v4i16((LAS s16x4*)p);
+    const s16x4 hi = __builtin_amdgcn_ds_read_tr16_b64_v4i16((LAS s16x4*)(p + 4 * RS));
+    return __builtin_shufflevector(lo, hi, 0, 1, 2, 3, 4, 5, 6, 7);
+}
+__device__ __forceinline__ int trofs(int lane, int RS) { const int i = lane & 15, g = lane >> 4; return (8 * g + (i >> 2)) * RS + 8 * (i & 3); }
+template <int CTRL, int ROWMASK> __device__ __forceinline__ float dppf(float old, float src) {
+    return __builtin_bit_cast(float, __builtin_amdgcn_update_dpp(__builtin_bit_cast(int, old), __builtin_bit_cast(int, src), CTRL, ROWMASK, 0xf, false)); }
+__device__ __forceinline__ float wave_incl_sum(float v) {
+    v += dppf<0x111, 0xf>(0.f, v); v += dppf<0x112, 0xf>(0.f, v); v += dppf<0x114, 0xf>(0.f, v); v += dppf<0x118, 0xf>(0.f, v);
+    v += dppf<0x142, 0xa>(0.f, v); v += dppf<0x143, 0xc>(0.f, v); return v; }
+__device__ __forceinline__ float wave_incl_max(float v) {
+    const float NI = -3.0e38f;
+    v = fmaxf(v, dppf<0x111, 0xf>(NI, v)); v = fmaxf(v, dppf<0x112, 0xf>(NI, v)); v = fmaxf(v, dppf<0x114, 0xf>(NI, v)); v = fmaxf(v, dppf<0x118, 0xf>(NI, v));
+    v = fmaxf(v, dppf<0x142, 0xa>(NI, v)); v = fmaxf(v, dppf<0x143, 0xc>(NI, v)); return v; }
+__device__ __forceinline__ float lane63(float v) { return __builtin_bit_cast(float, __builtin_amdgcn_readlane(__builtin_bit_cast(int, v), 63)); }
+__device__ __forceinline__ v4u scale8(const v4u& v, float s) { v4u o; o.x = pk2(bflo(v.x) * s, bfhi(v.x) * s); o.y = pk2(bflo(v.y) * s, bfhi(v.y) * s); o.z = pk2(bflo(v.z) * s, bfhi(v.z) * s); o.w = pk2(bflo(v.w) * s, bfhi(v.w) * s); return o; }
+
+constexpr int ML_QP = 0, ML_KS = 25600, ML_KW = 43008, ML_VX = 60416, ML_CT = 79872, ML_CT_BYTES = 39168, ML_VEC = 119040, ML_VECN = 336;
 constexpr float ML_SCALE = 0.08838834764831845f;
 __device__ __forceinline__ void mlstm_unit(Frame& F, int unit, const float* m_ib, const float* m_fb) {
     const int tid = F.tid, lane = F.lane, w = F.wave, fr = lane & 15, fq = lane >> 4;
     const int half = unit & 1, dir = (unit >> 1) & 1, h = (unit >> 2) & 3, b = unit >> 4;
     LAS unsigned char* L = F.lds;
     LAS float* vec = (LAS float*)(L + ML_VEC);
-    for (int i = tid; i < ML_VC_BYTES / 16; i += 512) ((LAS v4u*)(L + ML_VC))[i] = (v4u){0u, 0u, 0u, 0u};
-    __syncthreads();
-    if (tid < 32) ((LAS unsigned*)(L + ML_VC + 128 * 400))[tid] = 0x3f803f80u;
+    const int tro272 = trofs(lane, 272), tro304 = trofs(lane, 304);
+    for (int i = tid; i < ML_CT_BYTES / 16; i += 512) ((LAS v4u*)(L + ML_CT))[i] = (v4u){0u, 0u, 0u, 0u};
+    if (tid < 64) { *(LAS v4u*)(L + ML_VX + tid * 304 + 256) = (v4u){0x00003f80u, 0u, 0u, 0u}; *(LAS v4u*)(L + ML_VX + tid * 304 + 272) = (v4u){0u, 0u, 0u, 0u}; }
     f32x4 accS[9];
 #pragma unroll
     for (int t = 0; t < 9; ++t) accS[t] = (f32x4){0.f, 0.f, 0.f, 0.f};
@@ -480,46 +499,33 @@
     bf16* Hout = (bf16*)(F.ws + WS_HM) + (size_t)dir * MROWS * 1024 + h * 256 + half * 128;
     const float ib = m_ib[dir * 4 + h], fb = m_fb[dir * 4 + h];
     const int sr = tid >> 4, sc = tid & 15;
+    v4u q[2], k[2], v[2];
+    float g_i = 0.f, g_f = 0.f;
+#define ML_GATES(vb_, ig_raw, f_raw) do { \
+        const float ig_ = (ig_raw) + ib, fp_ = (f_raw) + fb; \
+        const float lf_ = fp_ >= 0.f ? -__logf(1.0f + __expf(-fp_)) : fp_ - __logf(1.0f + __expf(fp_)); \
+        const float bc_ = wave_incl_sum(lf_), a_ = ig_ - bc_, am_ = wave_incl_max(a_); \
+        const float Ml_ = fmaxf(m_st, am_), M63_ = lane63(Ml_), bl_ = lane63(bc_); \
+        (vb_)[lane] = a_; (vb_)[64 + lane] = Ml_; (vb_)[128 + lane] = __expf(-(bc_ + Ml_)); (vb_)[192 + lane] = __expf(m_st - Ml_) * ML_SCALE; (vb_)[256 + lane] = __expf(a_ - M63_); \
+        if (lane == 0) (vb_)[320] = __expf(m_st - M63_); \
+        m_st = bl_ + M63_; } while (0)
+#define ML_LOADQKV(jj) do { _Pragma("unroll") for (int p = 0; p < 2; ++p) { const int tt_ = (jj) * 64 + sr + 32 * p, t_ = dir ? (SEQ - 1 - tt_) : tt_; const size_t mr_ = (size_t)(b * SEQ + t_); \
+        q[p] = *(const v4u*)(Qg + mr_ * 256 + sc * 8); k[p] = *(const v4u*)(Kg + mr_ * 256 + sc * 8); v[p] = *(const v4u*)(Vg + mr_ * 256 + sc * 8); } } while (0)
+#define ML_LOADG(jj) do { const int tt_ = (jj) * 64 + lane, t_ = dir ? (SEQ - 1 - tt_) : tt_; const size_t mr_ = (size_t)(b * SEQ + t_); g_i = GATES[mr_ * 64 + dir * 4 + h]; g_f = GATES[mr_ * 64 + 8 + dir * 4 + h]; } while (0)
+    ML_LOADQKV(0);
+    if (w == 0) { ML_LOADG(0); ML_GATES(vec, g_i, g_f); ML_LOADG(1); }
+    __syncthreads();
     for (int j = 0; j < 32; ++j) {
-        v4u q[2], k[2], v[2];
-#pragma unroll
-        for (int p = 0; p < 2; ++p) { const int tt = j * 64 + sr + 32 * p, t = dir ? (SEQ - 1 - tt) : tt; const size_t mrow = (size_t)(b * SEQ + t);
-            q[p] = *(const v4u*)(Qg + mrow * 256 + sc * 8); k[p] = *(const v4u*)(Kg + mrow * 256 + sc * 8); v[p] = *(const v4u*)(Vg + mrow * 256 + sc * 8); }
-        if (w == 0) {
-            const int tt = j * 64 + lane, t = dir ? (SEQ - 1 - tt) : tt; const size_t mrow = (size_t)(b * SEQ + t);
-            const float ig = GATES[mrow * 64 + dir * 4 + h] + ib;
-            const float fp = GATES[mrow * 64 + 8 + dir * 4 + h] + fb;
-            const float lf = fp >= 0.f ? -log1pf(expf(-fp)) : fp - log1pf(expf(fp));
-            float bc = lf;
-#pragma unroll
-            for (int o = 1; o < 64; o <<= 1) { const float t2 = __shfl_up(bc, o); if (lane >= o) bc += t2; }
-            const float a = ig - bc;
-            float am = a;
-#pragma unroll
-            for (int o = 1; o < 64; o <<= 1) { const float t2 = __shfl_up(am, o); if (lane >= o) am = fmaxf(am, t2); }
-            const float Ml = fmaxf(m_st, am);
-            const float M63 = __shfl(Ml, 63), bl = __shfl(bc, 63);
-            vec[lane] = a; vec[64 + lane] = Ml; vec[128 + lane] = expf(-(bc + Ml)); vec[192 + lane] = expf(m_st - Ml) * ML_SCALE; vec[256 + lane] = expf(a - M63);
-            if (lane == 0) vec[320] = expf(m_st - M63);
-            m_st = bl + M63;
-        }
-#pragma unroll
-        for (int p = 0; p < 2; ++p) { const int r = sr + 32 * p;
-            *(LAS v4u*)(L + ML_QP + r * 400 + 128 + sc * 16) = q[p]; *(LAS v4u*)(L + ML_KS + r * 272 + sc * 16) = k[p]; *(LAS v4u*)(L + ML_VS + r * 272 + sc * 16) = v[p]; }
+        LAS float* vb = vec + (j & 1) * ML_VECN;
+#pragma unroll
+        for (int p = 0; p < 2; ++p) { const int r = sr + 32 * p; const float wsr = vb[256 + r];
+            *(LAS v4u*)(L + ML_QP + r * 400 + 128 + sc * 16) = q[p]; *(LAS v4u*)(L + ML_KS + r * 272 + sc * 16) = k[p];
+            *(LAS v4u*)(L + ML_KW + r * 272 + sc * 16) = scale8(k[p], wsr); *(LAS v4u*)(L + ML_VX + r * 304 + sc * 16) = v[p]; }
+        if (j + 1 < 32) ML_LOADQKV(j + 1);
+        if (w == 0 && j + 1 < 32) { LAS float* vn = vec + ((j + 1) & 1) * ML_VECN; ML_GATES(vn, g_i, g_f); if (j + 2 < 32) ML_LOADG(j + 2); }
         __syncthreads();
         {
-            const int s = tid & 63; const float ws = vec[256 + s];
-#pragma unroll
-            for (int p = 0; p < 2; ++p) { const int c = (tid >> 6) + 8 * p;
-                const v4u kk = *(const LAS v4u*)(L + ML_KS + s * 272 + c * 16), vv = *(const LAS v4u*)(L + ML_VS + s * 272 + c * 16);
-#pragma unroll
-                for (int i = 0; i < 8; ++i) {
-                    *(LAS unsigned short*)(L + ML_KWT + (c * 8 + i) * 144 + s * 2) = (unsigned short)f2bf(bfel(kk, i) * ws);
-                    const unsigned wv = vv[i >> 1]; *(LAS unsigned short*)(L + ML_VC + (c * 8 + i) * 400 + s * 2) = (unsigned short)((i & 1) ? (wv >> 16) : (wv & 0xffffu)); } }
-        }
-        __syncthreads();
-        {
-            const int lt = w & 3, l = lt * 16 + fr; const float Ml = vec[64 + l];
+            const int lt = w & 3, l = lt * 16 + fr; const float Ml = vb[64 + l];
 #pragma unroll
             for (int s2 = 0; s2 < 2; ++s2) { const int st = (w >> 2) * 2 + s2;
                 f32x4 acc = (f32x4){0.f, 0.f, 0.f, 0.f};
@@ -528,7 +534,7 @@
                     for (int ks = 0; ks < 4; ++ks) acc = MFMA16(ldfrag(L + ML_KS + (st * 16 + fr) * 272 + ks * 64 + fq * 16), ldfrag(L + ML_QP + l * 400 + 128 + ks * 64 + fq * 16), acc); }
                 f32x4 pv;
 #pragma unroll
-                for (int r = 0; r < 4; ++r) { const int s = st * 16 + 4 * fq + r; pv[r] = (s <= l) ? acc[r] * ML_SCALE * expf(fminf(vec[s] - Ml, 0.f)) : 0.f; }
+                for (int r = 0; r < 4; ++r) { const int s = st * 16 + 4 * fq + r; pv[r] = (s <= l) ? acc[r] * ML_SCALE * __expf(fminf(vb[s] - Ml, 0.f)) : 0.f; }
                 st8(L + ML_QP + l * 400 + (st * 16 + 4 * fq) * 2, pv); }
         }
         __syncthreads();
@@ -543,9 +549,10 @@
 #pragma unroll
             for (int t = 0; t < 5; ++t) { const int tile = (t < 4) ? (dq * 4 + t) : 8;
 #pragma unroll
-                for (int ks = 0; ks < 6; ++ks) { const bf16x8 a = ldfrag(L + ML_VC + (tile * 16 + fr) * 400 + ks * 64 + fq * 16);
-                    if (ks < 2) aPV[t] = MFMA16(a, bq[ks], aPV[t]); else aQC[t] = MFMA16(a, bq[ks], aQC[t]); } }
-            const float wi = vec[192 + l], eml = vec[128 + l];
+                for (int ks = 0; ks < 2; ++ks) aPV[t] = MFMA16(ldfrag_tr(L + ML_VX + (ks * 32) * 304 + tile * 32 + tro304, 304), bq[ks], aPV[t]);
+#pragma unroll
+                for (int ks = 0; ks < 4; ++ks) aQC[t] = MFMA16(ldfrag(L + ML_CT + (tile * 16 + fr) * 272 + ks * 64 + fq * 16), bq[2 + ks], aQC[t]); }
+            const float wi = vb[192 + l], eml = vb[128 + l];
             float den = aPV[4][0] + wi * aQC[4][0];
             den = __shfl(den, fr);
             const float inv = 1.0f / fmaxf(fabsf(den), eml);
@@ -555,177 +562,229 @@
                 *(v2u*)(Hout + mrow * 1024 + (dq * 4 + t4) * 16 + 4 * fq) = o; }
         }
         {
-            const float decay = vec[320];
+            const float decay = vb[320];
             bf16x8 ak[2];
 #pragma unroll
-            for (int ks = 0; ks < 2; ++ks) ak[ks] = ldfrag(L + ML_KWT + (w * 16 + fr) * 144 + ks * 64 + fq * 16);
+            for (int ks = 0; ks < 2; ++ks) ak[ks] = ldfrag_tr(L + ML_KW + (ks * 32) * 272 + w * 32 + tro272, 272);
 #pragma unroll
             for (int t = 0; t < 9; ++t) { accS[t] = accS[t] * decay;
 #pragma unroll
-                for (int ks = 0; ks < 2; ++ks) accS[t] = MFMA16(ak[ks], ldfrag(L + ML_VC + (t * 16 + fr) * 400 + ks * 64 + fq * 16), accS[t]); }
+                for (int ks = 0; ks < 2; ++ks) accS[t] = MFMA16(ak[ks], ldfrag_tr(L + ML_VX + (ks * 32) * 304 + t * 32 + tro304, 304), accS[t]); }
         }
         __syncthreads();
 #pragma unroll
-        for (int t = 0; t < 9; ++t) st8(L + ML_VC + (t * 16 + fr) * 400 + 128 + (w * 16 + 4 * fq) * 2, accS[t]);
+        for (int t = 0; t < 9; ++t) st8(L + ML_CT + (t * 16 + fr) * 272 + (w * 16 + 4 * fq) * 2, accS[t]);
     }
     __syncthreads();
-}
-
-constexpr int DN_ST = 0, DN_QS = 34816, DN_AT = 52224, DN_KDT = 61440, DN_VBT = 79872, DN_KBT = 98304, DN_KS = 116736, DN_VS = 134144, DN_VEC = 151552;
-constexpr int DN_PA = DN_KS, DN_PT = DN_KS + 9216, DN_XA = DN_KS + 18432, DN_WL = DN_KBT;
+#undef ML_GATES
+#undef ML_LOADQKV
+#undef ML_LOADG
+}
+
+constexpr int DN_ST = 0, DN_QS = 34816, DN_KS = 52224, DN_KD = 69632, DN_VS = 87040, DN_T1 = 104448, DN_T2 = 113664, DN_AT = 122880, DN_WL = 132096;
+constexpr int DN_VN = DN_VS;
+constexpr int DN_WREG = 19456;
+constexpr int DN_VEC = 8 * DN_WREG, DN_VECN = 264;
+constexpr size_t WS_TSCR = 501 * MiB;
 __device__ __forceinline__ void delta_unit(Frame& F, int unit, const float* d_alog, const float* d_dtb) {
-    const int tid = F.tid, lane = F.lane, w = F.wave, fr = lane & 15, fq = lane >> 4;
+    const int tid = F.tid, lane = F.lane, w = F.wave, fr0 = lane & 15, fq0 = lane >> 4;
     const int dir = unit & 1, h = (unit >> 1) & 7, b = unit >> 4;
     LAS unsigned char* L = F.lds;
     LAS float* vec = (LAS float*)(L + DN_VEC);
-    for (int i = tid; i < 34816 / 16; i += 512) ((LAS v4u*)(L + DN_ST))[i] = (v4u){0u, 0u, 0u, 0u};
     f32x4 accS[8];
 #pragma unroll
     for (int t = 0; t < 8; ++t) accS[t] = (f32x4){0.f, 0.f, 0.f, 0.f};
-    const float* GATES = (const float*)(F.ws + WS_GATES);
+    const float* Ga = (const float*)(F.ws + WS_GATES) + 16 + dir * 8 + h; const float* Gb = Ga + 16;
     const bf16* Qg = (const bf16*)(F.ws + WS_DQ) + h * 128; const bf16* Kg = (const bf16*)(F.ws + WS_DK) + h * 128; const bf16* Vg = (const bf16*)(F.ws + WS_DV) + h * 128;
     bf16* Oout = (bf16*)(F.ws + (dir ? WS_ODB : WS_ODF)) + h * 128;
-    const float Aexp = expf(d_alog[dir * 8 + h]), dtb = d_dtb[dir * 8 + h];
+    bf16* Tg = (bf16*)(F.ws + WS_TSCR) + (size_t)unit * (8 * 4096);
+    const float Aexp = __expf(d_alog[dir * 8 + h]), dtb = d_dtb[dir * 8 + h];
     const int sr = tid >> 4, sc = tid & 15;
-    const int tb = w & 3, ta0 = (w >> 2) * 2;
-    for (int j = 0; j < 32; ++j) {
-        v4u q[2], k[2], v[2];
-#pragma unroll
-        for (int p = 0; p < 2; ++p) { const int tt = j * 64 + sr + 32 * p, t = dir ? (SEQ - 1 - tt) : tt; const size_t mrow = (size_t)(b * SEQ + t);
-            q[p] = *(const v4u*)(Qg + mrow * 1024 + sc * 8); k[p] = *(const v4u*)(Kg + mrow * 1024 + sc * 8); v[p] = *(const v4u*)(Vg + mrow * 1024 + sc * 8); }
-        if (w == 0) {
-            const int tt = j * 64 + lane, t = dir ? (SEQ - 1 - tt) : tt; const size_t mrow = (size_t)(b * SEQ + t);
-            const float ap = GATES[mrow * 64 + 16 + dir * 8 + h] + dtb, bp = GATES[mrow * 64 + 32 + dir * 8 + h];
-            const float sp = ap > 0.f ? ap + log1pf(expf(-ap)) : log1pf(expf(ap));
-            const float g = -Aexp * sp, beta = 1.0f / (1.0f + expf(-bp));
-            float gc = g;
-#pragma unroll
-            for (int o = 1; o < 64; o <<= 1) { const float t2 = __shfl_up(gc, o); if (lane >= o) gc += t2; }
-            const float gl = __shfl(gc, 63);
-            vec[lane] = gc; vec[64 + lane] = beta; vec[128 + lane] = expf(gc); vec[192 + lane] = expf(gl - gc);
-            if (lane == 0) vec[256] = expf(gl);
-        }
-#pragma unroll
-        for (int p = 0; p < 2; ++p) { const int r = sr + 32 * p;
-            *(LAS v4u*)(L + DN_QS + r * 272 + sc * 16) = q[p]; *(LAS v4u*)(L + DN_KS + r * 272 + sc * 16) = k[p]; *(LAS v4u*)(L + DN_VS + r * 272 + sc * 16) = v[p]; }
+    v4u q[2], k[2], v[2], tT;
+    float g_a = 0.f, g_b = 0.f;
+#define DN_GB(a_raw, b_raw, gq_, beta_) const float ap_ = (a_raw) + dtb; const float sp_ = ap_ > 0.f ? ap_ + __logf(1.0f + __expf(-ap_)) : __logf(1.0f + __expf(ap_)); \
+        const float gq_ = -Aexp * sp_, beta_ = 1.0f / (1.0f + __expf(-(b_raw)));
+#define DN_GATES(vb_, a_raw, b_raw) do { DN_GB(a_raw, b_raw, gq__, beta__) const float gc_ = wave_incl_sum(gq__), gl_ = lane63(gc_); \
+        (vb_)[lane] = gc_; (vb_)[64 + lane] = beta__; (vb_)[128 + lane] = __expf(gc_); (vb_)[192 + lane] = __expf(gl_ - gc_); if (lane == 0) (vb_)[256] = __expf(gl_); } while (0)
+#define DN_LOADG(jj) do { const int tt_ = (jj) * 64 + lane, t_ = dir ? (SEQ - 1 - tt_) : tt_; const unsigned go_ = (unsigned)(b * SEQ + t_) * 256u; g_a = *(const float*)((const char*)Ga + go_); g_b = *(const float*)((const char*)Gb + go_); } while (0)
+#define DN_LOADQKV(jj) do { _Pragma("unroll") for (int p = 0; p < 2; ++p) { const int tt_ = (jj) * 64 + sr + 32 * p, t_ = dir ? (SEQ - 1 - tt_) : tt_; const unsigned ro_ = (unsigned)(b * SEQ + t_) * 2048u + (unsigned)sc * 16u; \
+        q[p] = *(const v4u*)((const char*)Qg + ro_); k[p] = *(const v4u*)((const char*)Kg + ro_); v[p] = *(const v4u*)((const char*)Vg + ro_); } \
+        tT = __builtin_nontemporal_load((const v4u*)((const char*)Tg + (unsigned)(((jj) & 7) * 8192 + tid * 16))); } while (0)
+    if (w == 0) { DN_LOADG(0); DN_GATES(vec, g_a, g_b); DN_LOADG(1); }
+    for (int grp = 0; grp < 4; ++grp) {
+        int fr = fr0, fq = fq0; asm volatile("" : "+v"(fr), "+v"(fq));
         __syncthreads();
         {
-            const int s = tid & 63; const float bs = vec[64 + s], fkd = vec[192 + s], fkb = bs * vec[128 + s];
-#pragma unroll
-            for (int p = 0; p < 2; ++p) { const int c = (tid >> 6) + 8 * p;
-                const v4u kk = *(const LAS v4u*)(L + DN_KS + s * 272 + c * 16), vv = *(const LAS v4u*)(L + DN_VS + s * 272 + c * 16);
-#pragma unroll
-                for (int i = 0; i < 8; ++i) { const float kf = bfel(kk, i), vf = bfel(vv, i); const int ro = (c * 8 + i) * 144 + s * 2;
-                    *(LAS unsigned short*)(L + DN_KDT + ro) = (unsigned short)f2bf(kf * fkd);
-                    *(LAS unsigned short*)(L + DN_KBT + ro) = (unsigned short)f2bf(kf * fkb);
-                    *(LAS unsigned short*)(L + DN_VBT + ro) = (unsigned short)f2bf(vf * bs); } }
+            const int c = grp * 8 + w; const int tro144 = trofs(fq * 16 + fr, 144);
+            LAS unsigned char* PA = L + w * DN_WREG; LAS unsigned char* XA = PA + 9216; LAS float* gv = (LAS float*)(PA + 18432);
+            { const int tt = c * 64 + lane, t = dir ? (SEQ - 1 - tt) : tt; const unsigned go = (unsigned)(b * SEQ + t) * 256u;
+              const float ar = *(const float*)((const char*)Ga + go), brw = *(const float*)((const char*)Gb + go);
+              DN_GB(ar, brw, gq, beta) gv[lane] = wave_incl_sum(gq); gv[64 + lane] = beta; }
+            f32x4 accX[4][4];
+#pragma unroll
+            for (int tb = 0; tb < 4; ++tb)
+#pragma unroll
+                for (int ta = 0; ta < 4; ++ta) accX[ta][tb] = (f32x4){0.f, 0.f, 0.f, 0.f};
+#pragma unroll
+            for (int kh = 0; kh < 2; ++kh) {
+                bf16x8 kf[4][2];
+#pragma unroll
+                for (int t4 = 0; t4 < 4; ++t4) { const int tt = c * 64 + t4 * 16 + fr, t = dir ? (SEQ - 1 - tt) : tt; const unsigned ro = (unsigned)(b * SEQ + t) * 2048u + (unsigned)fq * 16u;
+#pragma unroll
+                    for (int ks = 0; ks < 2; ++ks) kf[t4][ks] = *(const bf16x8*)((const char*)Kg + ro + (kh * 2 + ks) * 64); }
+#pragma unroll
+                for (int tb = 0; tb < 4; ++tb)
+#pragma unroll
+                    for (int ta = 0; ta < 4; ++ta) if (ta <= tb) {
+#pragma unroll
+                        for (int ks = 0; ks < 2; ++ks) accX[ta][tb] = MFMA16(kf[ta][ks], kf[tb][ks], accX[ta][tb]); }
+            }
+#pragma unroll
+            for (int tb = 0; tb < 4; ++tb)
+#pragma unroll
+                for (int ta = 0; ta < 4; ++ta) {
+                    const int bI = tb * 16 + fr, a0 = ta * 16 + 4 * fq;
+                    if (ta <= tb) {
+                        const f32x4 acc = accX[ta][tb];
+                        const float gcb = gv[bI], betab = gv[64 + bI];
+                        f32x4 vna, vxa;
+#pragma unroll
+                        for (int r = 0; r < 4; ++r) { const int aI = a0 + r; const float e = -betab * acc[r] * __expf(fminf(gcb - gv[aI], 0.f));
+                            if (ta == tb) { const int dd = (4 * fq + r) - fr; vna[r] = dd < 0 ? e : 0.f; vxa[r] = dd < 0 ? e : (dd == 0 ? 1.0f : 0.f); }
+                            else { vna[r] = e; vxa[r] = e; } }
+                        accX[ta][tb] = vxa;
+                        st8(PA + bI * 144 + a0 * 2, vna); st8(XA + bI * 144 + a0 * 2, vxa);
+                    } else { const f32x4 z = (f32x4){0.f, 0.f, 0.f, 0.f}; st8(PA + bI * 144 + a0 * 2, z); st8(XA + bI * 144 + a0 * 2, z); }
+                }
+#pragma unroll 1
+            for (int kk = 1; kk <= 6; ++kk) {
+                f32x4 accP[4][4];
+                bf16x8 fA[4][2];
+#pragma unroll
+                for (int ta = 0; ta < 4; ++ta)
+#pragma unroll
+                    for (int ks = 0; ks < 2; ++ks) if (ks >= (ta >> 1)) fA[ta][ks] = ldfrag_tr(PA + (ks * 32) * 144 + ta * 32 + tro144, 144);
+#pragma unroll
+                for (int tb = 0; tb < 4; ++tb) {
+                    bf16x8 pb[2], xb[2];
+#pragma unroll
+                    for (int ks = 0; ks < 2; ++ks) if (ks <= (tb >> 1)) { pb[ks] = ldfrag(PA + (tb * 16 + fr) * 144 + ks * 64 + fq * 16); xb[ks] = ldfrag(XA + (tb * 16 + fr) * 144 + ks * 64 + fq * 16); }
+#pragma unroll
+                    for (int ta = 0; ta < 4; ++ta) if (ta <= tb) {
+                        accP[ta][tb] = (f32x4){0.f, 0.f, 0.f, 0.f};
+#pragma unroll
+                        for (int ks = 0; ks < 2; ++ks) if (ks >= (ta >> 1) && ks <= (tb >> 1)) {
+                            if (kk <= 5) accP[ta][tb] = MFMA16(fA[ta][ks], pb[ks], accP[ta][tb]);
+                            if (kk >= 2) accX[ta][tb] = MFMA16(fA[ta][ks], xb[ks], accX[ta][tb]); } }
+                }
+#pragma unroll
+                for (int tb = 0; tb < 4; ++tb)
+#pragma unroll
+                    for (int ta = 0; ta < 4; ++ta) if (ta <= tb) { const int off = (tb * 16 + fr) * 144 + (ta * 16 + 4 * fq) * 2;
+                        if (kk <= 5) st8(PA + off, accP[ta][tb]);
+                        if (kk >= 2) st8(XA + off, accX[ta][tb]); }
+            }
+            bf16* Tc = Tg + (size_t)w * 4096;
+#pragma unroll
+            for (int tb = 0; tb < 4; ++tb)
+#pragma unroll
+                for (int ta = 0; ta < 4; ++ta) { v2u o; if (ta <= tb) { o.x = pk2(accX[ta][tb][0], accX[ta][tb][1]); o.y = pk2(accX[ta][tb][2], accX[ta][tb][3]); } else { o.x = 0u; o.y = 0u; }
+                    *(v2u*)((char*)Tc + (unsigned)(((tb * 16 + fr) * 64 + ta * 16 + 4 * fq) * 2)) = o; }
         }
         __syncthreads();
-        f32x4 accX[2];
-        {
-            f32x4 aKK[2], aQK[2];
-#pragma unroll
-            for (int x = 0; x < 2; ++x) { aKK[x] = (f32x4){0.f, 0.f, 0.f, 0.f}; aQK[x] = (f32x4){0.f, 0.f, 0.f, 0.f}; }
-#pragma unroll
-            for (int ks = 0; ks < 4; ++ks) {
-                const bf16x8 kb = ldfrag(L + DN_KS + (tb * 16 + fr) * 272 + ks * 64 + fq * 16), qb = ldfrag(L + DN_QS + (tb * 16 + fr) * 272 + ks * 64 + fq * 16);
-#pragma unroll
-                for (int x = 0; x < 2; ++x) { const bf16x8 ka = ldfrag(L + DN_KS + ((ta0 + x) * 16 + fr) * 272 + ks * 64 + fq * 16);
-                    aKK[x] = MFMA16(ka, kb, aKK[x]); aQK[x] = MFMA16(ka, qb, aQK[x]); } }
+#pragma unroll
+        for (int t8 = 0; t8 < 8; ++t8) st8(L + DN_ST + (t8 * 16 + fr) * 272 + (w * 16 + 4 * fq) * 2, accS[t8]);
+        DN_LOADQKV(grp * 8);
+        for (int jc = 0; jc < 8; ++jc) {
+            const int j = grp * 8 + jc; asm volatile("" : "+v"(fr), "+v"(fq)); const int tro272 = trofs(fq * 16 + fr, 272);
+            LAS float* vb = vec + (j & 1) * DN_VECN;
+#pragma unroll
+            for (int p = 0; p < 2; ++p) { const int r = sr + 32 * p; const float kds = vb[192 + r];
+                *(LAS v4u*)(L + DN_QS + r * 272 + sc * 16) = q[p]; *(LAS v4u*)(L + DN_KS + r * 272 + sc * 16) = k[p];
+                *(LAS v4u*)(L + DN_KD + r * 272 + sc * 16) = scale8(k[p], kds); *(LAS v4u*)(L + DN_VS + r * 272 + sc * 16) = v[p]; }
+            {
+                const int tr = tid >> 3, c0 = (tid & 7) * 8; v4u t1, t2;
+#pragma unroll
+                for (int i = 0; i < 4; ++i) { const float b0 = vb[64 + c0 + 2 * i], b1 = vb[64 + c0 + 2 * i + 1], e0 = vb[128 + c0 + 2 * i], e1 = vb[128 + c0 + 2 * i + 1];
+                    const float x0 = bflo(tT[i]) * b0, x1 = bfhi(tT[i]) * b1; t1[i] = pk2(x0, x1); t2[i] = pk2(x0 * e0, x1 * e1); }
+                *(LAS v4u*)(L + DN_T1 + tr * 144 + c0 * 2) = t1; *(LAS v4u*)(L + DN_T2 + tr * 144 + c0 * 2) = t2; }
+            if (jc + 1 < 8) DN_LOADQKV(j + 1);
+            if (w == 0 && j + 1 < 32) { LAS float* vn = vec + ((j + 1) & 1) * DN_VECN; DN_GATES(vn, g_a, g_b); if (j + 2 < 32) DN_LOADG(j + 2); }
             __syncthreads();
-            const int bI = tb * 16 + fr; const float gcb = vec[bI], betab = vec[64 + bI];
-#pragma unroll
-            for (int x = 0; x < 2; ++x) { const int a0 = (ta0 + x) * 16 + 4 * fq;
-                f32x4 vat, vna, vnt, vxa;
-#pragma unroll
-                for (int r = 0; r < 4; ++r) { const int aI = a0 + r; const float gca = vec[aI], betaa = vec[64 + aI];
-                    vat[r] = (aI <= bI) ? aQK[x][r] * expf(fminf(gcb - gca, 0.f)) : 0.f;
-                    vna[r] = (aI < bI) ? -betab * aKK[x][r] * expf(fminf(gcb - gca, 0.f)) : 0.f;
-                    vnt[r] = (bI < aI) ? -betaa * aKK[x][r] * expf(fminf(gca - gcb, 0.f)) : 0.f;
-                    vxa[r] = vna[r] + ((aI == bI) ? 1.0f : 0.f); }
-                accX[x] = vxa;
-                st8(L + DN_AT + bI * 144 + a0 * 2, vat); st8(L + DN_PA + bI * 144 + a0 * 2, vna); st8(L + DN_PT + bI * 144 + a0 * 2, vnt); st8(L + DN_XA + bI * 144 + a0 * 2, vxa); }
-        }
-        __syncthreads();
-        for (int kk = 1; kk <= 6; ++kk) {
-            f32x4 aPA[2], aPT[2];
-#pragma unroll
-            for (int x = 0; x < 2; ++x) { aPA[x] = (f32x4){0.f, 0.f, 0.f, 0.f}; aPT[x] = (f32x4){0.f, 0.f, 0.f, 0.f}; }
-#pragma unroll
-            for (int ks = 0; ks < 2; ++ks) {
-                const int ko = ks * 64 + fq * 16;
-                const bf16x8 pa_b = ldfrag(L + DN_PA + (tb * 16 + fr) * 144 + ko), pt_b = ldfrag(L + DN_PT + (tb * 16 + fr) * 144 + ko), xa_b = ldfrag(L + DN_XA + (tb * 16 + fr) * 144 + ko);
-#pragma unroll
-                for (int x = 0; x < 2; ++x) {
-                    const bf16x8 pt_a = ldfrag(L + DN_PT + ((ta0 + x) * 16 + fr) * 144 + ko), pa_a = ldfrag(L + DN_PA + ((ta0 + x) * 16 + fr) * 144 + ko);
-                    if (kk >= 2) accX[x] = MFMA16(pt_a, xa_b, accX[x]);
-                    if (kk <= 5) { aPA[x] = MFMA16(pt_a, pa_b, aPA[x]); aPT[x] = MFMA16(pa_a, pt_b, aPT[x]); } } }
+            f32x4 accU[4];
+            {
+                const int tb = w & 3, bI = tb * 16 + fr; const float gcb = vb[bI];
+#pragma unroll
+                for (int x = 0; x < 2; ++x) { const int ta = (w >> 2) * 2 + x, a0 = ta * 16 + 4 * fq;
+                    f32x4 acc = (f32x4){0.f, 0.f, 0.f, 0.f};
+                    if (ta <= tb) {
+#pragma unroll
+                        for (int ks = 0; ks < 4; ++ks) acc = MFMA16(ldfrag(L + DN_KS + (ta * 16 + fr) * 272 + ks * 64 + fq * 16), ldfrag(L + DN_QS + bI * 272 + ks * 64 + fq * 16), acc); }
+                    f32x4 vat;
+#pragma unroll
+                    for (int r = 0; r < 4; ++r) { const int aI = a0 + r; const float e = acc[r] * __expf(fminf(gcb - vb[aI], 0.f)); vat[r] = (ta < tb || (ta == tb && 4 * fq + r <= fr)) ? e : 0.f; }
+                    st8(L + DN_AT + bI * 144 + a0 * 2, vat); }
+                f32x4 accW[4];
+#pragma unroll
+                for (int lt = 0; lt < 4; ++lt) { accU[lt] = (f32x4){0.f, 0.f, 0.f, 0.f}; accW[lt] = (f32x4){0.f, 0.f, 0.f, 0.f}; }
+#pragma unroll
+                for (int ks = 0; ks < 2; ++ks) {
+                    const bf16x8 vtr = ldfrag_tr(L + DN_VS + (ks * 32) * 272 + w * 32 + tro272, 272), ktr = ldfrag_tr(L + DN_KS + (ks * 32) * 272 + w * 32 + tro272, 272);
+#pragma unroll
+                    for (int lt = 0; lt < 4; ++lt) if (ks <= (lt >> 1)) {
+                        accU[lt] = MFMA16(ldfrag(L + DN_T1 + (lt * 16 + fr) * 144 + ks * 64 + fq * 16), vtr, accU[lt]);
+                        accW[lt] = MFMA16(ktr, ldfrag(L + DN_T2 + (lt * 16 + fr) * 144 + ks * 64 + fq * 16), accW[lt]); } }
+#pragma unroll
+                for (int lt = 0; lt < 4; ++lt) { const f32x4 nw = -accW[lt]; st8(L + DN_WL + (lt * 16 + fr) * 272 + (w * 16 + 4 * fq) * 2, nw); }
+            }
             __syncthreads();
-            const int bI = tb * 16 + fr;
-#pragma unroll
-            for (int x = 0; x < 2; ++x) { const int a0 = (ta0 + x) * 16 + 4 * fq;
-                if (kk >= 2) st8(L + DN_XA + bI * 144 + a0 * 2, accX[x]);
-                if (kk <= 5) { st8(L + DN_PA + bI * 144 + a0 * 2, aPA[x]); st8(L + DN_PT + bI * 144 + a0 * 2, aPT[x]); } }
+            {
+#pragma unroll
+                for (int ks = 0; ks < 4; ++ks) { const int ko = ks * 64 + fq * 16;
+                    const bf16x8 sb = ldfrag(L + DN_ST + (w * 16 + fr) * 272 + ko);
+#pragma unroll
+                    for (int lt = 0; lt < 4; ++lt) accU[lt] = MFMA16(ldfrag(L + DN_WL + (lt * 16 + fr) * 272 + ko), sb, accU[lt]); }
+#pragma unroll
+                for (int lt = 0; lt < 4; ++lt) st8(L + DN_VN + (w * 16 + fr) * 144 + (lt * 16 + 4 * fq) * 2, accU[lt]);
+            }
             __syncthreads();
-        }
-        f32x4 accU[4];
-        {
-            f32x4 accW[4];
-#pragma unroll
-            for (int lt = 0; lt < 4; ++lt) { accU[lt] = (f32x4){0.f, 0.f, 0.f, 0.f}; accW[lt] = (f32x4){0.f, 0.f, 0.f, 0.f}; }
-#pragma unroll
-            for (int ks = 0; ks < 2; ++ks) { const int ko = ks * 64 + fq * 16;
-                const bf16x8 vb = ldfrag(L + DN_VBT + (w * 16 + fr) * 144 + ko), kb = ldfrag(L + DN_KBT + (w * 16 + fr) * 144 + ko);
-#pragma unroll
-                for (int lt = 0; lt < 4; ++lt) { const bf16x8 tf = ldfrag(L + DN_XA + (lt * 16 + fr) * 144 + ko);
-                    accU[lt] = MFMA16(tf, vb, accU[lt]); accW[lt] = MFMA16(kb, tf, accW[lt]); } }
+            {
+                const int lt = w & 3, dq = w >> 2, l = lt * 16 + fr;
+                f32x4 aOA[4], aOQ[4];
+#pragma unroll
+                for (int t = 0; t < 4; ++t) { aOA[t] = (f32x4){0.f, 0.f, 0.f, 0.f}; aOQ[t] = (f32x4){0.f, 0.f, 0.f, 0.f}; }
+#pragma unroll
+                for (int ks = 0; ks < 2; ++ks) { const int ko = ks * 64 + fq * 16; const bf16x8 ab = ldfrag(L + DN_AT + l * 144 + ko);
+#pragma unroll
+                    for (int t = 0; t < 4; ++t) aOA[t] = MFMA16(ldfrag(L + DN_VN + ((dq * 4 + t) * 16 + fr) * 144 + ko), ab, aOA[t]); }
+#pragma unroll
+                for (int ks = 0; ks < 4; ++ks) { const int ko = ks * 64 + fq * 16; const bf16x8 qb = ldfrag(L + DN_QS + l * 272 + ko);
+#pragma unroll
+                    for (int t = 0; t < 4; ++t) aOQ[t] = MFMA16(ldfrag(L + DN_ST + ((dq * 4 + t) * 16 + fr) * 272 + ko), qb, aOQ[t]); }
+                const float egl_l = vb[128 + l];
+                const int tt = j * 64 + l, t = dir ? (SEQ - 1 - tt) : tt; const unsigned oo = (unsigned)(b * SEQ + t) * 2048u + (unsigned)(dq * 64 + 4 * fq) * 2u;
+#pragma unroll
+                for (int t4 = 0; t4 < 4; ++t4) { const f32x4 ov = aOA[t4] + aOQ[t4] * egl_l; v2u o; o.x = pk2(ov[0], ov[1]); o.y = pk2(ov[2], ov[3]);
+                    *(v2u*)((char*)Oout + oo + t4 * 32) = o; }
+                const float egl = vb[256];
+                bf16x8 ak[2];
+#pragma unroll
+                for (int ks = 0; ks < 2; ++ks) ak[ks] = ldfrag_tr(L + DN_KD + (ks * 32) * 272 + w * 32 + tro272, 272);
+#pragma unroll
+                for (int t8 = 0; t8 < 8; ++t8) { accS[t8] = accS[t8] * egl;
+#pragma unroll
+                    for (int ks = 0; ks < 2; ++ks) accS[t8] = MFMA16(ak[ks], ldfrag(L + DN_VN + (t8 * 16 + fr) * 144 + ks * 64 + fq * 16), accS[t8]); }
+            }
             __syncthreads();
 #pragma unroll
-            for (int lt = 0; lt < 4; ++lt) { const f32x4 nw = -accW[lt]; st8(L + DN_WL + (lt * 16 + fr) * 272 + (w * 16 + 4 * fq) * 2, nw); }
-        }
-        __syncthreads();
-        {
-#pragma unroll
-            for (int ks = 0; ks < 4; ++ks) { const int ko = ks * 64 + fq * 16;
-                const bf16x8 sb = ldfrag(L + DN_ST + (w * 16 + fr) * 272 + ko);
-#pragma unroll
-                for (int lt = 0; lt < 4; ++lt) accU[lt] = MFMA16(ldfrag(L + DN_WL + (lt * 16 + fr) * 272 + ko), sb, accU[lt]); }
-#pragma unroll
-            for (int lt = 0; lt < 4; ++lt) st8(L + DN_VBT + (w * 16 + fr) * 144 + (lt * 16 + 4 * fq) * 2, accU[lt]);
-        }
-        __syncthreads();
-        {
-            const int lt = w & 3, dq = w >> 2, l = lt * 16 + fr;
-            f32x4 aOA[4], aOQ[4];
-#pragma unroll
-            for (int t = 0; t < 4; ++t) { aOA[t] = (f32x4){0.f, 0.f, 0.f, 0.f}; aOQ[t] = (f32x4){0.f, 0.f, 0.f, 0.f}; }
-#pragma unroll
-            for (int ks = 0; ks < 2; ++ks) { const int ko = ks * 64 + fq * 16; const bf16x8 ab = ldfrag(L + DN_AT + l * 144 + ko);
-#pragma unroll
-                for (int t = 0; t < 4; ++t) aOA[t] = MFMA16(ldfrag(L + DN_VBT + ((dq * 4 + t) * 16 + fr) * 144 + ko), ab, aOA[t]); }
-#pragma unroll
-            for (int ks = 0; ks < 4; ++ks) { const int ko = ks * 64 + fq * 16; const bf16x8 qb = ldfrag(L + DN_QS + l * 272 + ko);
-#pragma unroll
-                for (int t = 0; t < 4; ++t) aOQ[t] = MFMA16(ldfrag(L + DN_ST + ((dq * 4 + t) * 16 + fr) * 272 + ko), qb, aOQ[t]); }
-            const float egl_l = vec[128 + l];
-            const int tt = j * 64 + l, t = dir ? (SEQ - 1 - tt) : tt; const size_t mrow = (size_t)(b * SEQ + t);
-#pragma unroll
-            for (int t4 = 0; t4 < 4; ++t4) { const f32x4 ov = aOA[t4] + aOQ[t4] * egl_l; v2u o; o.x = pk2(ov[0], ov[1]); o.y = pk2(ov[2], ov[3]);
-                *(v2u*)(Oout + mrow * 1024 + (dq * 4 + t4) * 16 + 4 * fq) = o; }
-            const float egl = vec[256];
-            bf16x8 ak[2];
-#pragma unroll
-            for (int ks = 0; ks < 2; ++ks) ak[ks] = ldfrag(L + DN_KDT + (w * 16 + fr) * 144 + ks * 64 + fq * 16);
-#pragma unroll
-            for (int t8 = 0; t8 < 8; ++t8) { accS[t8] = accS[t8] * egl;
-#pragma unroll
-                for (int ks = 0; ks < 2; ++ks) accS[t8] = MFMA16(ak[ks], ldfrag(L + DN_VBT + (t8 * 16 + fr) * 144 + ks * 64 + fq * 16), accS[t8]); }
-        }
-        __syncthreads();
-#pragma unroll
-        for (int t8 = 0; t8 < 8; ++t8) st8(L + DN_ST + (t8 * 16 + fr) * 272 + (w * 16 + 4 * fq) * 2, accS[t8]);
+            for (int t8 = 0; t8 < 8; ++t8) st8(L + DN_ST + (t8 * 16 + fr) * 272 + (w * 16 + 4 * fq) * 2, accS[t8]);
+        }
     }
     __syncthreads();
+#undef DN_GB
+#undef DN_GATES
+#undef DN_LOADG
+#undef DN_LOADQKV
 }
 
 __device__ __forceinline__ void p4_combine(Frame& F, const float* m_ng, const float* d_ng) {
@@ -811,8 +870,8 @@
     if (IN(2)) { p2_conv(F, args.in[6]); if (BOTH(2)) GRID_BAR(); }
     if (IN(3)) {
         const int u = F.vcu;
-        if (u < 128) mlstm_unit(F, u, args.in[3], args.in[4]);
-        else if (u < 256) delta_unit(F, u - 128, args.in[7], args.in[8]);
+        if (u < 128) { if (args.pad != 2) mlstm_unit(F, u, args.in[3], args.in[4]); }
+        else if (u < 256) { if (args.pad != 1) delta_unit(F, u - 128, args.in[7], args.in[8]); }
         if (BOTH(3)) GRID_BAR();
     }
     if (IN(4)) { p4_combine(F, args.in[5], args.in[9]); if (BOTH(4)) GRID_BAR(); }
@@ -864,8 +923,17 @@
     Args a{};
     for (int i = 0; i < 17; ++i) a.in[i] = (const float*)d_in[i];
     a.out = (float*)d_out; a.ws = (unsigned char*)d_ws;
-    for (int li = 0; li < N_LAUNCHES; ++li) {
-        a.ph_lo = (N_LAUNCHES == PER_PHASE) ? li : 0; a.ph_hi = (N_LAUNCHES == PER_PHASE) ? li + 1 : PER_PHASE; a.li = li;
+#ifdef PROBE_PH
+    const int nl = 2; const int plo[2] = {0, PROBE_PH}, phi[2] = {PROBE_PH + 1, PER_PHASE};
+#else
+    const int nl = N_LAUNCHES; const int plo[2] = {0, 0}, phi[2] = {PER_PHASE, PER_PHASE};
+#endif
+    for (int li = 0; li < nl; ++li) {
+        if (li > 0 && N_LAUNCHES != PER_PHASE) (void)hipMemsetAsync((char*)d_ws + WS_CTL, 0, CTL_ZERO_BYTES, stream);
+#ifdef PROBE_SKIP
+        a.pad = (li == 1) ? PROBE_SKIP : 0;
+#endif
+        a.ph_lo = (N_LAUNCHES == PER_PHASE) ? li : plo[li & 1]; a.ph_hi = (N_LAUNCHES == PER_PHASE) ? li + 1 : phi[li & 1]; a.li = li;
         hipLaunchKernelGGL(hybrid_fwd, dim3(grid), dim3(NWAVES * 64), LDS_BYTES, stream, a);
         const hipError_t le = hipPeekAtLastError();
         if (le != hipSuccess) { fprintf(stderr, "kernel_launch: launch %d failed: %s\n", li, hipGetErrorName(le)); break; }
```

After: 2.592 ms. 1.06x faster.
